# Kernel tuning notes

Measured on AMD Instinct MI355X. Metric: run time of the kernel, lower is better.

Reference implementation:

```python
"""Hybrid parallel-head-group decoder (HGRN2 | gated DeltaNet | Mamba-2 SSD | retention), one inference step over DEPTH layers.

Each layer: h = h + W_out[l] @ concat_g( gate_g * mixer_g(RMSNorm(h)) ), where all four head groups read columns of ONE
combined input projection W_in[l]. A final RMSNorm follows the last layer. 16 learned meta tokens are prepended to every
prompt sequence (positions 0..15) and dropped from y_prompt; sample sequences already hold them in their recurrent state.

Inputs:
  x_prompt       (BATCH, SEQ, D_MODEL)
  x_sample       (DEC_BATCH, DEC_SEQ, D_MODEL)      tokens at positions PAST_LEN .. PAST_LEN+DEC_SEQ-1
  state_hgrn     (DEPTH, DEC_BATCH, HG_HEADS, HEAD_DIM, HEAD_DIM)   HGRN2 state S (forget/key dim, value dim)
  state_gdn      (DEPTH, DEC_BATCH, GDN_HEADS, HEAD_DIM, HEAD_DIM)  gated-delta state S (key dim, value dim)
  state_gdn_conv (DEPTH, DEC_BATCH, CONV_W-1, GDN_CONV_DIM)         last CONV_W-1 pre-conv q/k/v rows
  state_ssd      (DEPTH, DEC_BATCH, SSD_HEADS, SSD_STATE, HEAD_DIM) SSD state h (state dim, head dim)
  state_ssd_conv (DEPTH, DEC_BATCH, CONV_W-1, SSD_CONV_DIM)         last CONV_W-1 pre-conv x/B/C rows
  state_ret      (DEPTH, DEC_BATCH, RET_HEADS, HEAD_DIM, HEAD_DIM)  retention state (key dim, value dim)
  followed by the weights (per-layer arrays stacked on a leading DEPTH axis).
Returns the tuple
  (y_prompt (BATCH, SEQ, D_MODEL), y_sample (DEC_BATCH, DEC_SEQ, D_MODEL),
   new_hgrn_p, new_gdn_p, new_gdn_conv_p, new_ssd_p, new_ssd_conv_p, new_ret_p,   shapes as the state inputs with BATCH
   new_hgrn_s, new_gdn_s, new_gdn_conv_s, new_ssd_s, new_ssd_conv_s, new_ret_s)   shapes as the state inputs (DEC_BATCH)
"""
import math
import jax, jax.numpy as jnp
from jax import lax
import numpy as np

D_MODEL = 1024
BATCH = 8
SEQ = 2048
DEPTH = 4
DEC_BATCH = 128
DEC_SEQ = 1
PAST_LEN = 16384

N_MIXERS = 4
MIX_W = D_MODEL
GROUP_W = MIX_W // N_MIXERS
HEAD_DIM = 64
HG_HEADS = GROUP_W // HEAD_DIM
GDN_HEADS = GROUP_W // HEAD_DIM
SSD_HEADS = GROUP_W // HEAD_DIM
RET_HEADS = GROUP_W // HEAD_DIM
SSD_GROUPS = 2
SSD_STATE = 128
CONV_W = 4
GDN_CONV_DIM = 3 * GROUP_W
SSD_CONV_DIM = GROUP_W + 2 * SSD_GROUPS * SSD_STATE
N_META = 16
CHUNK = 64
ROPE_BASE = 10000.0
EPS = 1e-6
TINY = 1e-30
DT_MIN = 1e-3
DT_MAX = 1e-1
QK_SCALE = HEAD_DIM ** -0.5
IN_SIZES = (GROUP_W, GROUP_W, GROUP_W, GROUP_W,
            GDN_CONV_DIM, GROUP_W, GDN_HEADS, GDN_HEADS,
            SSD_CONV_DIM, GROUP_W, SSD_HEADS,
            GROUP_W, GROUP_W, GROUP_W, GROUP_W)
IN_DIM = sum(IN_SIZES)
F32 = jnp.float32


def group_rms_norm(x, w, groups):
    b, t, width = x.shape
    xg = x.astype(F32).reshape(b, t, groups, width // groups)
    xg = xg * lax.rsqrt(jnp.mean(xg * xg, axis=-1, keepdims=True) + EPS)
    return xg.reshape(b, t, width) * w


def rms_norm(x, w):
    return group_rms_norm(x, w, 1)


def group_norm(x, w, bias, groups):
    b, t, width = x.shape
    xg = x.astype(F32).reshape(b, t, groups, width // groups)
    mu = jnp.mean(xg, axis=-1, keepdims=True)
    xc = xg - mu
    xg = xc * lax.rsqrt(jnp.mean(xc * xc, axis=-1, keepdims=True) + EPS)
    return xg.reshape(b, t, width) * w + bias


def l2_normalize(x):
    return x * lax.rsqrt(jnp.sum(x * x, axis=-1, keepdims=True) + EPS)


def to_heads(x, n):
    b, t, w = x.shape
    return x.reshape(b, t, n, w // n).transpose(0, 2, 1, 3)


def from_heads(o):
    b, h, t, d = o.shape
    return o.transpose(0, 2, 1, 3).reshape(b, t, h * d)


def to_chunks(a):
    b, h, t = a.shape[:3]
    return jnp.moveaxis(a.reshape(b, h, t // CHUNK, CHUNK, *a.shape[3:]), 2, 0)


def from_chunks(o):
    o = jnp.moveaxis(o, 0, 2)
    return o.reshape(o.shape[0], o.shape[1], -1, o.shape[-1])


def masked_exp(diff, mask):
    return jnp.where(mask, jnp.exp(jnp.where(mask, diff, 0.0)), 0.0)


def causal_conv(u, ctx, w, b=None):
    full = jnp.concatenate([ctx.astype(u.dtype), u], axis=1)
    y = lax.conv_general_dilated(full, w[:, None, :].astype(u.dtype), window_strides=(1,), padding='VALID',
                                 dimension_numbers=('NWC', 'WIO', 'NWC'), feature_group_count=u.shape[-1])
    if b is not None:
        y = y + b
    return y, full[:, full.shape[1] - (CONV_W - 1):]


def rotary(x, pos):
    half = x.shape[-1] // 2
    inv_freq = 1.0 / (ROPE_BASE ** jnp.linspace(0.0, 1.0, half, dtype=F32))
    ang = pos[:, None] * inv_freq[None, :]
    cos, sin = jnp.cos(ang), jnp.sin(ang)
    x1, x2 = x[..., :half], x[..., half:]
    return jnp.concatenate([x1 * cos - x2 * sin, x2 * cos + x1 * sin], axis=-1)


def chunk_scalar_decay(S, xs):
    q, k, v, g = xs
    c = g.shape[-1]
    G = jnp.cumsum(g, axis=-1)
    causal = jnp.tril(jnp.ones((c, c), bool))
    decay = masked_exp(G[..., :, None] - G[..., None, :], causal)
    scores = jnp.einsum('bhik,bhjk->bhij', q, k) * decay
    o = (jnp.einsum('bhij,bhjv->bhiv', scores, v)
         + jnp.einsum('bhik,bhkv->bhiv', q * jnp.exp(G)[..., None], S))
    g_last = G[..., -1:]
    S_new = (jnp.exp(g_last)[..., None] * S
             + jnp.einsum('bhjk,bhjv->bhkv', k * jnp.exp(g_last - G)[..., None], v))
    return S_new, o


def step_scalar_decay(S, xs):
    q, k, v, g = xs
    S = jnp.exp(g)[..., None, None] * S + k[..., :, None] * v[..., None, :]
    return S, jnp.einsum('bhk,bhkv->bhv', q, S)


def chunk_vector_decay(S, xs):
    q, k, v, g = xs
    c = g.shape[2]
    G = jnp.cumsum(g, axis=2)
    causal = jnp.tril(jnp.ones((c, c), bool))
    diff = G[:, :, :, None, :] - G[:, :, None, :, :]
    decay = masked_exp(diff, causal[:, :, None])
    scores = jnp.einsum('bhik,bhjk,bhijk->bhij', q, k, decay)
    o = (jnp.einsum('bhij,bhjv->bhiv', scores, v)
         + jnp.einsum('bhik,bhkv->bhiv', q * jnp.exp(G), S))
    g_last = G[:, :, -1]
    S_new = (jnp.exp(g_last)[..., None] * S
             + jnp.einsum('bhjk,bhjv->bhkv', k * jnp.exp(g_last[:, :, None] - G), v))
    return S_new, o


def step_vector_decay(S, xs):
    q, k, v, g = xs
    S = jnp.exp(g)[..., None] * S + k[..., :, None] * v[..., None, :]
    return S, jnp.einsum('bhk,bhkv->bhv', q, S)


def chunk_gated_delta(S, xs):
    q, k, v, g, beta = xs
    c = g.shape[-1]
    G = jnp.cumsum(g, axis=-1)
    causal = jnp.tril(jnp.ones((c, c), bool))
    strict = jnp.tril(jnp.ones((c, c), bool), -1)
    decay = masked_exp(G[..., :, None] - G[..., None, :], causal)
    m = jnp.where(strict, jnp.einsum('bhik,bhjk->bhij', k, k) * decay * beta[..., :, None], 0.0)
    lhs = jnp.eye(c, dtype=m.dtype) + m
    rhs = jnp.concatenate([v * beta[..., None], k * (beta * jnp.exp(G))[..., None]], axis=-1)
    sol = lax.linalg.triangular_solve(lhs, rhs, left_side=True, lower=True, unit_diagonal=True)
    dv = v.shape[-1]
    u = sol[..., :dv] - jnp.einsum('bhik,bhkv->bhiv', sol[..., dv:], S)
    qk = jnp.einsum('bhik,bhjk->bhij', q, k) * decay
    o = (jnp.einsum('bhik,bhkv->bhiv', q * jnp.exp(G)[..., None], S)
         + jnp.einsum('bhij,bhjv->bhiv', qk, u))
    g_last = G[..., -1:]
    S_new = (jnp.exp(g_last)[..., None] * S
             + jnp.einsum('bhjk,bhjv->bhkv', k * jnp.exp(g_last - G)[..., None], u))
    return S_new, o


def step_gated_delta(S, xs):
    q, k, v, g, beta = xs
    S = jnp.exp(g)[..., None, None] * S
    u = beta[..., None] * (v - jnp.einsum('bhk,bhkv->bhv', k, S))
    S = S + k[..., :, None] * u[..., None, :]
    return S, jnp.einsum('bhk,bhkv->bhv', q, S)


def run_mixer(chunk_fn, step_fn, args, S0, prompt):
    if prompt:
        S, o_meta = chunk_fn(S0, tuple(a[:, :, :N_META] for a in args))
        S, o = lax.scan(chunk_fn, S, tuple(to_chunks(a[:, :, N_META:]) for a in args))
        return S, jnp.concatenate([o_meta, from_chunks(o)], axis=2)
    S, o = lax.scan(step_fn, S0, tuple(jnp.moveaxis(a, 2, 0) for a in args))
    return S, jnp.moveaxis(o, 0, 2)


def mixer(hn, pos, w_in_l, lb, hgrn_norm_w_l, gdn_conv_w_l, gdn_a_log_l, gdn_dt_bias_l, gdn_norm_w_l,
          ssd_conv_w_l, ssd_conv_b_l, ssd_a_log_l, ssd_dt_bias_l, ssd_d_l, ssd_norm_w_l,
          ret_norm_w_l, ret_norm_b_l, w_out_l,
          s_hgrn, s_gdn, gdn_ctx, s_ssd, ssd_ctx, s_ret, prompt):
    bsz, t, _ = hn.shape
    proj = jnp.einsum('btd,de->bte', hn, w_in_l)
    offsets = [int(o) for o in np.cumsum(IN_SIZES)[:-1]]
    (a_q, a_f, a_i, a_z, b_qkv, b_z, b_a, b_b, c_xbc, c_z, c_dt,
     d_q, d_k, d_v, d_z) = jnp.split(proj, offsets, axis=-1)

    a_k = (1.0 - lb) * jax.nn.sigmoid(-a_f)
    log_f = jnp.log(jnp.maximum(lb + (1.0 - lb) * jax.nn.sigmoid(a_f), TINY))
    s_hgrn, o_a = run_mixer(chunk_vector_decay, step_vector_decay,
                            (to_heads(jax.nn.silu(a_q), HG_HEADS) * QK_SCALE, to_heads(a_k, HG_HEADS),
                             to_heads(a_i, HG_HEADS), to_heads(log_f, HG_HEADS)), s_hgrn, prompt)
    y_a = group_rms_norm(from_heads(o_a), hgrn_norm_w_l, HG_HEADS) * jax.nn.silu(a_z)

    b_conv, gdn_ctx = causal_conv(b_qkv, gdn_ctx, gdn_conv_w_l)
    b_q, b_k, b_v = jnp.split(jax.nn.silu(b_conv), 3, axis=-1)
    b_g = jnp.swapaxes(-jnp.exp(gdn_a_log_l) * jax.nn.softplus(b_a + gdn_dt_bias_l), 1, 2)
    b_beta = jnp.swapaxes(jax.nn.sigmoid(b_b), 1, 2)
    s_gdn, o_b = run_mixer(chunk_gated_delta, step_gated_delta,
                           (l2_normalize(to_heads(b_q, GDN_HEADS)) * QK_SCALE, l2_normalize(to_heads(b_k, GDN_HEADS)),
                            to_heads(b_v, GDN_HEADS), b_g, b_beta), s_gdn, prompt)
    y_b = group_rms_norm(from_heads(o_b), gdn_norm_w_l, GDN_HEADS) * jax.nn.silu(b_z)

    c_conv, ssd_ctx = causal_conv(c_xbc, ssd_ctx, ssd_conv_w_l, ssd_conv_b_l)
    c_x, c_b, c_c = jnp.split(jax.nn.silu(c_conv), [GROUP_W, GROUP_W + SSD_GROUPS * SSD_STATE], axis=-1)
    dt_h = jnp.swapaxes(jax.nn.softplus(c_dt + ssd_dt_bias_l), 1, 2)
    x_h = to_heads(c_x, SSD_HEADS)
    b_h = jnp.repeat(to_heads(c_b, SSD_GROUPS), SSD_HEADS // SSD_GROUPS, axis=1)
    c_h = jnp.repeat(to_heads(c_c, SSD_GROUPS), SSD_HEADS // SSD_GROUPS, axis=1)
    s_ssd, o_c = run_mixer(chunk_scalar_decay, step_scalar_decay,
                           (c_h, b_h, x_h * dt_h[..., None], dt_h * (-jnp.exp(ssd_a_log_l))[:, None]),
                           s_ssd, prompt)
    o_c = o_c + ssd_d_l[:, None, None] * x_h
    y_c = group_rms_norm(from_heads(o_c) * jax.nn.silu(c_z), ssd_norm_w_l, SSD_GROUPS)

    ret_log_decay = jnp.log1p(-jnp.exp2(-5.0 - jnp.arange(RET_HEADS, dtype=F32)))
    ret_g = jnp.broadcast_to(ret_log_decay[None, :, None], (bsz, RET_HEADS, t))
    s_ret, o_d = run_mixer(chunk_scalar_decay, step_scalar_decay,
                           (rotary(to_heads(d_q, RET_HEADS), pos), rotary(to_heads(d_k, RET_HEADS), pos) * QK_SCALE,
                            to_heads(d_v, RET_HEADS), ret_g), s_ret, prompt)
    y_d = group_norm(from_heads(o_d), ret_norm_w_l, ret_norm_b_l, RET_HEADS) * jax.nn.silu(d_z)

    y = jnp.concatenate([y_a, y_b, y_c, y_d], axis=-1)
    out = jnp.einsum('bte,ed->btd', y, w_out_l)
    return out, (s_hgrn, s_gdn, gdn_ctx, s_ssd, ssd_ctx, s_ret)


def zero_states(bsz):
    return (jnp.zeros((bsz, HG_HEADS, HEAD_DIM, HEAD_DIM), F32),
            jnp.zeros((bsz, GDN_HEADS, HEAD_DIM, HEAD_DIM), F32),
            jnp.zeros((bsz, CONV_W - 1, GDN_CONV_DIM), F32),
            jnp.zeros((bsz, SSD_HEADS, SSD_STATE, HEAD_DIM), F32),
            jnp.zeros((bsz, CONV_W - 1, SSD_CONV_DIM), F32),
            jnp.zeros((bsz, RET_HEADS, HEAD_DIM, HEAD_DIM), F32))


def stack_states(states, i, like):
    return jnp.stack([s[i] for s in states]).astype(like.dtype)


def setup_inputs(seed: int = 0) -> dict:
    key = jax.random.key(seed)
    ks = jax.random.split(key, 28)

    def nrm(k, shape, scale):
        return scale * jax.random.normal(k, shape, F32)

    def gain(k, shape):
        return 1.0 + 0.05 * jax.random.normal(k, shape, F32)

    def a_log(k, n):
        return jnp.log(jax.random.uniform(k, (DEPTH, n), F32, 1.0, 16.0))

    def dt_bias(k, n):
        dt = jnp.exp(jax.random.uniform(k, (DEPTH, n), F32, math.log(DT_MIN), math.log(DT_MAX)))
        return dt + jnp.log(-jnp.expm1(-dt))

    return {
        'x_prompt': nrm(ks[0], (BATCH, SEQ, D_MODEL), 1.0),
        'x_sample': nrm(ks[1], (DEC_BATCH, DEC_SEQ, D_MODEL), 1.0),
        'state_hgrn': nrm(ks[2], (DEPTH, DEC_BATCH, HG_HEADS, HEAD_DIM, HEAD_DIM), 0.5),
        'state_gdn': nrm(ks[3], (DEPTH, DEC_BATCH, GDN_HEADS, HEAD_DIM, HEAD_DIM), 0.5),
        'state_gdn_conv': nrm(ks[4], (DEPTH, DEC_BATCH, CONV_W - 1, GDN_CONV_DIM), 1.0),
        'state_ssd': nrm(ks[5], (DEPTH, DEC_BATCH, SSD_HEADS, SSD_STATE, HEAD_DIM), 0.5),
        'state_ssd_conv': nrm(ks[6], (DEPTH, DEC_BATCH, CONV_W - 1, SSD_CONV_DIM), 1.0),
        'state_ret': nrm(ks[7], (DEPTH, DEC_BATCH, RET_HEADS, HEAD_DIM, HEAD_DIM), 2.0),
        'meta_tokens': nrm(ks[8], (N_META, D_MODEL), 1.0),
        'norm_w': gain(ks[9], (DEPTH, D_MODEL)),
        'w_in': nrm(ks[10], (DEPTH, D_MODEL, IN_DIM), D_MODEL ** -0.5),
        'hgrn_lb_logits': nrm(ks[11], (DEPTH, GROUP_W), 0.5),
        'hgrn_norm_w': gain(ks[12], (DEPTH, GROUP_W)),
        'gdn_conv_w': nrm(ks[13], (DEPTH, CONV_W, GDN_CONV_DIM), CONV_W ** -0.5),
        'gdn_a_log': a_log(ks[14], GDN_HEADS),
        'gdn_dt_bias': dt_bias(ks[15], GDN_HEADS),
        'gdn_norm_w': gain(ks[16], (DEPTH, GROUP_W)),
        'ssd_conv_w': nrm(ks[17], (DEPTH, CONV_W, SSD_CONV_DIM), CONV_W ** -0.5),
        'ssd_conv_b': nrm(ks[18], (DEPTH, SSD_CONV_DIM), 0.02),
        'ssd_a_log': a_log(ks[19], SSD_HEADS),
        'ssd_dt_bias': dt_bias(ks[20], SSD_HEADS),
        'ssd_d': gain(ks[21], (DEPTH, SSD_HEADS)),
        'ssd_norm_w': gain(ks[22], (DEPTH, GROUP_W)),
        'ret_norm_w': gain(ks[23], (DEPTH, GROUP_W)),
        'ret_norm_b': nrm(ks[24], (DEPTH, GROUP_W), 0.02),
        'w_out': nrm(ks[25], (DEPTH, MIX_W, D_MODEL), MIX_W ** -0.5),
        'final_norm_w': gain(ks[26], (D_MODEL,)),
    }


def reference(x_prompt, x_sample, state_hgrn, state_gdn, state_gdn_conv, state_ssd, state_ssd_conv, state_ret,
              meta_tokens, norm_w, w_in, hgrn_lb_logits, hgrn_norm_w, gdn_conv_w, gdn_a_log, gdn_dt_bias, gdn_norm_w,
              ssd_conv_w, ssd_conv_b, ssd_a_log, ssd_dt_bias, ssd_d, ssd_norm_w, ret_norm_w, ret_norm_b,
              w_out, final_norm_w):
    bsz = x_prompt.shape[0]
    lb_w = jax.nn.softmax(hgrn_lb_logits.astype(F32), axis=0)
    lb_all = jnp.maximum(jnp.cumsum(lb_w, axis=0) - lb_w[0], 0.0)

    meta = jnp.broadcast_to(meta_tokens.astype(F32)[None], (bsz, N_META, D_MODEL))
    hp = jnp.concatenate([meta, x_prompt.astype(F32)], axis=1)
    hs = x_sample.astype(F32)
    pos_p = jnp.arange(hp.shape[1], dtype=F32)
    pos_s = PAST_LEN + jnp.arange(hs.shape[1], dtype=F32)

    st_p, st_s = [], []
    for l in range(DEPTH):
        lw = (w_in[l], lb_all[l], hgrn_norm_w[l], gdn_conv_w[l], gdn_a_log[l], gdn_dt_bias[l], gdn_norm_w[l],
              ssd_conv_w[l], ssd_conv_b[l], ssd_a_log[l], ssd_dt_bias[l], ssd_d[l], ssd_norm_w[l],
              ret_norm_w[l], ret_norm_b[l], w_out[l])
        dp, sp = mixer(rms_norm(hp, norm_w[l]), pos_p, *lw, *zero_states(bsz), True)
        hp = hp + dp
        past = tuple(a[l].astype(F32) for a in (state_hgrn, state_gdn, state_gdn_conv,
                                                 state_ssd, state_ssd_conv, state_ret))
        ds, ss = mixer(rms_norm(hs, norm_w[l]), pos_s, *lw, *past, False)
        hs = hs + ds
        st_p.append(sp)
        st_s.append(ss)

    y_prompt = rms_norm(hp[:, N_META:], final_norm_w).astype(x_prompt.dtype)
    y_sample = rms_norm(hs, final_norm_w).astype(x_sample.dtype)
    return (y_prompt, y_sample,
            stack_states(st_p, 0, state_hgrn), stack_states(st_p, 1, state_gdn),
            stack_states(st_p, 2, state_gdn_conv), stack_states(st_p, 3, state_ssd),
            stack_states(st_p, 4, state_ssd_conv), stack_states(st_p, 5, state_ret),
            stack_states(st_s, 0, state_hgrn), stack_states(st_s, 1, state_gdn),
            stack_states(st_s, 2, state_gdn_conv), stack_states(st_s, 3, state_ssd),
            stack_states(st_s, 4, state_ssd_conv), stack_states(st_s, 5, state_ret))
```

## Files before the change

kernel.hip:

```cpp
#include <hip/hip_runtime.h>
#include <hip/hip_cooperative_groups.h>
#include <cstdio>
#include <cstdint>

#define LAS __attribute__((address_space(3)))
typedef unsigned short bf16_t;
typedef short bf16x8 __attribute__((ext_vector_type(8)));
typedef float f32x4 __attribute__((ext_vector_type(4)));
typedef unsigned u32x4 __attribute__((ext_vector_type(4)));
typedef unsigned u32x2 __attribute__((ext_vector_type(2)));

constexpr int DM = 1024, NB = 8, SEQ = 2048, DEPTH = 4, DECB = 128, NMETA = 16, TP = SEQ + NMETA;
constexpr int MP = NB * TP;
constexpr int MROWS = MP + DECB;
constexpr int IN_DIM = 4108, NBIG = 4096, NSM = 12;
constexpr int PASTLEN = 16384;
constexpr float EPSF = 1e-6f;
constexpr int PC_AQ = 0, PC_AF = 256, PC_AI = 512, PC_AZ = 768, PC_BQKV = 1024, PC_BZ = 1792, PC_CXBC = 2048, PC_CZ = 2816, PC_DQ = 3072, PC_DK = 3328, PC_DV = 3584, PC_DZ = 3840;

constexpr size_t WS_BAR = 0;
constexpr size_t WS_WINT = 16384;
constexpr size_t WS_WOUTT = WS_WINT + (size_t)NBIG * DM * 2;
constexpr size_t WS_WSM = WS_WOUTT + (size_t)DM * DM * 2;
constexpr size_t WS_LB = WS_WSM + (size_t)DEPTH * NSM * DM * 4;
constexpr size_t WS_ROT = WS_LB + (size_t)DEPTH * 256 * 4;
constexpr size_t ROT_BYTES = ((size_t)(TP + 1) * 64 * 4 + 255) / 256 * 256;
constexpr size_t WS_H = WS_ROT + ROT_BYTES;
constexpr size_t WS_HB = WS_H + (size_t)MROWS * DM * 4;
constexpr size_t WS_RS = WS_HB + (size_t)MROWS * DM * 2;
constexpr size_t WS_PSM = WS_RS + (size_t)MROWS * 4;
constexpr size_t WS_PROJ = WS_PSM + (size_t)MROWS * NSM * 4;
constexpr size_t WS_Y = WS_PROJ + (size_t)MROWS * NBIG * 2;
constexpr size_t WS_E = WS_Y + (size_t)MROWS * DM * 2;
constexpr size_t WS_END = WS_E + (size_t)NB * 33 * 4 * 41728;

constexpr size_t O_YP = 0;
constexpr size_t O_YS = O_YP + (size_t)NB * SEQ * DM;
constexpr size_t O_HGRN_P = O_YS + (size_t)DECB * DM;
constexpr size_t O_GDN_P = O_HGRN_P + (size_t)DEPTH * NB * 4 * 64 * 64;
constexpr size_t O_GCONV_P = O_GDN_P + (size_t)DEPTH * NB * 4 * 64 * 64;
constexpr size_t O_SSD_P = O_GCONV_P + (size_t)DEPTH * NB * 3 * 768;
constexpr size_t O_SCONV_P = O_SSD_P + (size_t)DEPTH * NB * 4 * 128 * 64;
constexpr size_t O_RET_P = O_SCONV_P + (size_t)DEPTH * NB * 3 * 768;
constexpr size_t O_HGRN_S = O_RET_P + (size_t)DEPTH * NB * 4 * 64 * 64;
constexpr size_t O_GDN_S = O_HGRN_S + (size_t)DEPTH * DECB * 4 * 64 * 64;
constexpr size_t O_GCONV_S = O_GDN_S + (size_t)DEPTH * DECB * 4 * 64 * 64;
constexpr size_t O_SSD_S = O_GCONV_S + (size_t)DEPTH * DECB * 3 * 768;
constexpr size_t O_SCONV_S = O_SSD_S + (size_t)DEPTH * DECB * 4 * 128 * 64;
constexpr size_t O_RET_S = O_SCONV_S + (size_t)DEPTH * DECB * 3 * 768;
constexpr size_t O_END = O_RET_S + (size_t)DEPTH * DECB * 4 * 64 * 64;

struct Params {
    const float* x_prompt; const float* x_sample;
    const float* st_hgrn; const float* st_gdn; const float* st_gconv; const float* st_ssd; const float* st_sconv; const float* st_ret;
    const float* meta; const float* norm_w; const float* w_in; const float* lb_logits; const float* hgrn_norm_w;
    const float* gdn_conv_w; const float* gdn_a_log; const float* gdn_dt_bias; const float* gdn_norm_w;
    const float* ssd_conv_w; const float* ssd_conv_b; const float* ssd_a_log; const float* ssd_dt_bias; const float* ssd_d; const float* ssd_norm_w;
    const float* ret_norm_w; const float* ret_norm_b; const float* w_out; const float* final_norm_w;
    float* out; unsigned char* ws;
};

__device__ __forceinline__ float bf2f(bf16_t b) { return __uint_as_float(((unsigned)b) << 16); }
__device__ __forceinline__ bf16_t f2bf(float f) { unsigned u = __float_as_uint(f); u += 0x7FFFu + ((u >> 16) & 1u); return (bf16_t)(u >> 16); }
__device__ __forceinline__ unsigned pack_bf2(float lo, float hi) { return (unsigned)f2bf(lo) | ((unsigned)f2bf(hi) << 16); }
__device__ __forceinline__ float sigmoid_f(float x) { return 1.0f / (1.0f + __expf(-x)); }
__device__ __forceinline__ float silu_f(float x) { return x / (1.0f + __expf(-x)); }
__device__ __forceinline__ float softplus_f(float x) { return x > 20.0f ? x : log1pf(__expf(x)); }
__device__ __forceinline__ int opaque_tid() { int t = threadIdx.x; asm volatile("" : "+v"(t)); return t; }
__device__ __forceinline__ float lane_xor(float v, int k, int lane) { return __int_as_float(__builtin_amdgcn_ds_bpermute((lane ^ k) << 2, __float_as_int(v))); }
__device__ __forceinline__ float lane_up(float v, int k, int lane) { return __int_as_float(__builtin_amdgcn_ds_bpermute(((lane - k) & 63) << 2, __float_as_int(v))); }
__device__ __forceinline__ float wave_sum(float v, int lane) {
#pragma unroll
    for (int o = 32; o > 0; o >>= 1) v += lane_xor(v, o, lane);
    return v;
}


#define XB_TMO      128
#define XB_XCNT(j)  (256  + 64 * (j))
#define XB_XSUB(j)  (1280 + 64 * (j))
#define XB_XGEN(j)  (2304 + 64 * (j))
#define XB_TOP      3328
#define XB_TOPGEN   3392
#define XCD_BAR_WORDS 3456
#define XB_SPIN_CAP (1u << 22)
__device__ __forceinline__ unsigned xb_ld(unsigned* p)              { return __hip_atomic_load(p, __ATOMIC_RELAXED, __HIP_MEMORY_SCOPE_AGENT); }
__device__ __forceinline__ unsigned xb_add(unsigned* p, unsigned v) { return __hip_atomic_fetch_add(p, v, __ATOMIC_RELAXED, __HIP_MEMORY_SCOPE_AGENT); }
__device__ __forceinline__ unsigned xb_xcc_id() { return (unsigned)__builtin_amdgcn_s_getreg((3 << 11) | 20) & 0xFu; }
#define XB_SPIN(cond, bar) do { unsigned _sp = 0; while (cond) { __builtin_amdgcn_s_sleep(1); \
    if ((++_sp & 255u) == 0u) { if (xb_ld(&(bar)[XB_TMO])) break; if (_sp > XB_SPIN_CAP) { atomicAdd(&(bar)[XB_TMO], 1u); break; } } } } while (0)
struct XcdBarrier { unsigned* bar; unsigned x; volatile LAS unsigned* st; };
__device__ __forceinline__ XcdBarrier xcd_barrier_post(unsigned* bar, volatile LAS unsigned* st) {
    XcdBarrier b; b.bar = bar; b.x = xb_xcc_id(); b.st = st;
    if (threadIdx.x == 0) (void)xb_add(&bar[XB_XCNT(b.x)], 1u);
    return b;
}
__device__ __forceinline__ void xcd_barrier_complete(unsigned* bar, unsigned x, unsigned& nloc, unsigned& nx) {
    const unsigned G = gridDim.x * gridDim.y * gridDim.z;
    unsigned sum, cnt, mine, sp = 0u;
    for (;;) {
        sum = 0u; cnt = 0u; mine = 0u;
#pragma unroll
        for (unsigned j = 0; j < 16; ++j) { const unsigned c = xb_ld(&bar[XB_XCNT(j)]); sum += c; cnt += (c > 0u) ? 1u : 0u; mine = (j == x) ? c : mine; }
        if (sum == G) break;
        __builtin_amdgcn_s_sleep(1);
        if ((++sp & 255u) == 0u) { if (xb_ld(&bar[XB_TMO])) break; if (sp > XB_SPIN_CAP) { atomicAdd(&bar[XB_TMO], 1u); break; } }
    }
    nloc = mine > 0u ? mine : 1u; nx = cnt > 0u ? cnt : 1u;
}
__device__ __forceinline__ void xcd_barrier(const XcdBarrier& b0) {
    asm volatile("s_waitcnt vmcnt(0)" ::: "memory");
    __syncthreads();
    if (threadIdx.x == 0) {
        XcdBarrier b = b0; { unsigned x = xb_xcc_id(); asm volatile("" : "+s"(x)); b.x = x; }
        unsigned* bar = b.bar;
        __builtin_amdgcn_s_waitcnt(0);
        unsigned nloc = b.st[0], nx = b.st[1];
        if (nloc == 0u) { xcd_barrier_complete(bar, b.x, nloc, nx); b.st[0] = nloc; b.st[1] = nx; }
        const unsigned old = xb_add(&bar[XB_XSUB(b.x)], 1u);
        const unsigned gen = old / nloc;
        if (old + 1u == (gen + 1u) * nloc) {
            __builtin_amdgcn_fence(__ATOMIC_RELEASE, "agent");
            asm volatile("s_waitcnt vmcnt(0)" ::: "memory");
            const unsigned og = xb_add(&bar[XB_TOP], 1u);
            const unsigned tg = og / nx;
            if (og + 1u == (tg + 1u) * nx) xb_add(&bar[XB_TOPGEN], 1u);
            else XB_SPIN(xb_ld(&bar[XB_TOPGEN]) == tg, bar);
            __builtin_amdgcn_fence(__ATOMIC_ACQUIRE, "agent");
            xb_add(&bar[XB_XGEN(b.x)], 1u);
            asm volatile("s_waitcnt vmcnt(0)" ::: "memory");
        } else {
            XB_SPIN(xb_ld(&bar[XB_XGEN(b.x)]) == gen, bar);
            __builtin_amdgcn_fence(__ATOMIC_ACQUIRE, "agent");
            asm volatile("s_waitcnt vmcnt(0)" ::: "memory");
        }
    }
    __syncthreads();
}

namespace pg8 {
constexpr int BM = 256, BK = 64, HALF = 128, HTB = HALF * BK * 2, STAGE_BYTES = 8 * HTB, NXCD = 8, WGM = 8;
__host__ __device__ __forceinline__ int lds_byte(int r, int c) { const int st = (r >> 4) * 2 + (c >> 5), rr = r & 15, cc = c & 31, ob = rr * 64 + cc * 2; return st * 1024 + (ob ^ (((ob >> 9) & 1) << 5)); }
__host__ __device__ __forceinline__ void stage_rc(int b, int& R, int& C) { const int st = b / 1024, sb = b % 1024, swz = sb ^ (((sb >> 9) & 1) << 5); R = (st >> 1) * 16 + swz / 64; C = (st & 1) * 32 + (swz % 64) / 2; }
__host__ __device__ __forceinline__ int perm32(int rho) { const int n = rho >> 4, i = rho & 15; return 8 * (i >> 2) + 4 * n + (i & 3); }
struct Unit { int pm, pn; };
struct Gemm { const bf16_t* A; const bf16_t* Bt; int M, N, K; };
struct StaticOrder {
    int nM, nN, nwg, G, c;
    __host__ __device__ void init(int M, int N, int G_, int c_) { nM = M / BM; nN = N / BM; nwg = nM * nN; G = G_; c = c_; }
    __host__ __device__ bool next(int i, Unit& u) const {
        const long L = (long)i * G + c; if (L >= nwg) return false;
        int wgid = (int)L; { const int q = nwg / NXCD, r = nwg % NXCD, xcd = wgid % NXCD, off = wgid / NXCD; wgid = (xcd < r ? xcd * (q + 1) : r * (q + 1) + (xcd - r) * q) + off; }
        const int nig = WGM * nN, gid = wgid / nig, fm = gid * WGM, gsz = (nM - fm) < WGM ? (nM - fm) : WGM;
        u.pm = fm + ((wgid % nig) % gsz); u.pn = (wgid % nig) / gsz; return true;
    }
    __device__ __forceinline__ void a_ready(const Unit&) const {}
    __device__ __forceinline__ void done(const Unit&) const {}
};
typedef float f32x2_t __attribute__((ext_vector_type(2)));
typedef __bf16 bf16x2n_t __attribute__((ext_vector_type(2)));
__device__ __forceinline__ unsigned cvt_pk_bf16(float lo, float hi) { const f32x2_t f = {lo, hi}; return __builtin_bit_cast(unsigned, __builtin_convertvector(f, bf16x2n_t)); }

struct EpiProj {
    static constexpr bool PERM = true, AFTER_DRAIN = false;
    bf16_t* O; int ldc; const float* rs;
    __device__ __forceinline__ void operator()(const f32x4 (&acc)[2][2][4][2], const Unit& u, int wr, int wc, int fr, int fq) const {
        const int row0 = u.pm * BM + wr * 64 + fr; const int col0 = u.pn * BM + wc * 32 + 8 * fq;
#pragma unroll
        for (int ai = 0; ai < 2; ++ai)
#pragma unroll
            for (int m = 0; m < 4; ++m) { const int row = row0 + ai * HALF + m * 16; const float s = rs[row]; bf16_t* rowp = O + (size_t)row * ldc + col0;
#pragma unroll
                for (int bj = 0; bj < 2; ++bj) { const f32x4 v0 = acc[ai][bj][m][0] * s, v1 = acc[ai][bj][m][1] * s;
                    u32x4 w; w.x = cvt_pk_bf16(v0[0], v0[1]); w.y = cvt_pk_bf16(v0[2], v0[3]); w.z = cvt_pk_bf16(v1[0], v1[1]); w.w = cvt_pk_bf16(v1[2], v1[3]);
                    *(u32x4*)(rowp + bj * HALF) = w; } }
    }
};
struct EpiResid {
    static constexpr bool PERM = false, AFTER_DRAIN = false;
    float* C; int ldc;
    __device__ __forceinline__ void operator()(const f32x4 (&acc)[2][2][4][2], const Unit& u, int wr, int wc, int fr, int fq) const {
        const int row0 = u.pm * BM + wr * 64 + fr, col0 = u.pn * BM + wc * 32 + 4 * fq;
#pragma unroll
        for (int ai = 0; ai < 2; ++ai)
#pragma unroll
            for (int m = 0; m < 4; ++m) { float* rowp = C + (size_t)(row0 + ai * HALF + m * 16) * ldc + col0;
#pragma unroll
                for (int bj = 0; bj < 2; ++bj)
#pragma unroll
                    for (int n = 0; n < 2; ++n) { f32x4* p = (f32x4*)(rowp + bj * HALF + n * 16); *p = *p + acc[ai][bj][m][n]; } }
    }
};

template <class Epi, class Sched>
__device__ __forceinline__ void gemm_phase(LAS unsigned char* lds, const Gemm g, const Sched& S, const Epi& E) {
    const int tid = opaque_tid(), wid = __builtin_amdgcn_readfirstlane(tid >> 6), lane = tid & 63, wr = wid >> 2, wc = wid & 3, fr = lane & 15, fq = lane >> 4;
    const int K = g.K, nt = K / BK;
    unsigned voffA[2], voffB[2];
#pragma unroll
    for (int i = 0; i < 2; ++i) { int R, C; stage_rc(tid * 16 + i * 8192, R, C); const int Rb = Epi::PERM ? ((R & ~31) + perm32(R & 31)) : R;
        voffA[i] = (unsigned)(R * K + C) * 2u; voffB[i] = (unsigned)(Rb * K + C) * 2u; }
    const size_t kstep = (size_t)(BK * 2);
    const size_t hstep = (size_t)HALF * K * 2;
    const size_t tstep = 2 * hstep;
    const unsigned ldsw = (unsigned)wid * 1024u;
    const int aoff = lds_byte(wr * 64 + fr, fq * 8), boff = lds_byte(wc * 32 + fr, fq * 8);
#define PG8_SA(b, h) (((b) * 2 + (h)) * HTB)
#define PG8_SB(b, h) ((4 + (b) * 2 + (h)) * HTB)
#define PG8_STAGE(bufoff, gbase, voff) do { _Pragma("unroll") for (int _i = 0; _i < 2; ++_i) \
        __builtin_amdgcn_global_load_lds((const unsigned*)((const char*)(gbase) + (voff)[_i]), (LAS unsigned*)(lds + (bufoff) + ldsw + _i * 8192), 16, 0, 0); } while (0)
#define PG8_LDA(dst, b, h) do { _Pragma("unroll") for (int m = 0; m < 4; ++m) _Pragma("unroll") for (int k = 0; k < 2; ++k) dst[m][k] = *(const LAS bf16x8*)(lds + PG8_SA(b, h) + aoff + m * 2048 + k * 1024); } while (0)
#define PG8_LDB(dst, b, h) do { _Pragma("unroll") for (int n = 0; n < 2; ++n) _Pragma("unroll") for (int k = 0; k < 2; ++k) dst[n][k] = *(const LAS bf16x8*)(lds + PG8_SB(b, h) + boff + n * 2048 + k * 1024); } while (0)
#define PG8_MMA(ai, bj, At, Bt) do { __builtin_amdgcn_s_setprio(1); _Pragma("unroll") for (int m = 0; m < 4; ++m) _Pragma("unroll") for (int n = 0; n < 2; ++n) _Pragma("unroll") for (int k = 0; k < 2; ++k) \
        acc[ai][bj][m][n] = __builtin_amdgcn_mfma_f32_16x16x32_bf16(Bt[n][k], At[m][k], acc[ai][bj][m][n], 0, 0, 0); __builtin_amdgcn_s_setprio(0); } while (0)
#define PG8_WAIT_V(n) asm volatile("s_waitcnt vmcnt(" #n ")" ::: "memory")
#define PG8_WAIT_L(n) asm volatile("s_waitcnt lgkmcnt(" #n ")" ::: "memory")
#define PG8_BAR __builtin_amdgcn_s_barrier()
#define PG8_SCHED __builtin_amdgcn_sched_barrier(0)
    Unit cur, nxt; int ui = 0;
    if (!S.next(0, cur)) return;
    f32x4 acc[2][2][4][2];
#pragma unroll
    for (int a = 0; a < 2; ++a)
#pragma unroll
        for (int b = 0; b < 2; ++b)
#pragma unroll
            for (int m = 0; m < 4; ++m)
#pragma unroll
                for (int n = 0; n < 2; ++n) acc[a][b][m][n] = (f32x4){0.f, 0.f, 0.f, 0.f};
    bf16x8 At[4][2], B0[2][2], B1[2][2];
    const char* cA = (const char*)g.A + (size_t)cur.pm * tstep; const char* cB = (const char*)g.Bt + (size_t)cur.pn * tstep;
    S.a_ready(cur);
    PG8_STAGE(PG8_SB(0, 0), cB, voffB); PG8_STAGE(PG8_SA(0, 0), cA, voffA); PG8_STAGE(PG8_SB(0, 1), cB + hstep, voffB); PG8_STAGE(PG8_SA(0, 1), cA + hstep, voffA);
    if (wr == 1) PG8_BAR;
    PG8_WAIT_V(4); PG8_BAR;
    PG8_STAGE(PG8_SB(1, 0), cB + kstep, voffB); PG8_STAGE(PG8_SA(1, 0), cA + kstep, voffA); PG8_STAGE(PG8_SB(1, 1), cB + hstep + kstep, voffB);
    PG8_WAIT_V(6); PG8_BAR;
    for (;;) {
        const bool has_next = S.next(ui + 1, nxt);
        const char* nA = has_next ? (const char*)g.A + (size_t)nxt.pm * tstep : cA; const char* nB = has_next ? (const char*)g.Bt + (size_t)nxt.pn * tstep : cB;
        for (int t = 0; t < nt; t += 2) {
            const bool last = (t == nt - 2);
            const char* a1 = cA + (size_t)(t + 1) * kstep;
            const char* a2 = last ? nA : cA + (size_t)(t + 2) * kstep; const char* b2 = last ? nB : cB + (size_t)(t + 2) * kstep;
            const char* a3 = a2 + kstep; const char* b3 = b2 + kstep;
            if (last && has_next) S.a_ready(nxt);
            PG8_LDB(B0, 0, 0); PG8_SCHED; PG8_LDA(At, 0, 0); PG8_STAGE(PG8_SA(1, 1), a1 + hstep, voffA);
            PG8_WAIT_L(8); PG8_BAR; PG8_WAIT_L(0); PG8_MMA(0, 0, At, B0); PG8_BAR; PG8_SCHED;
            PG8_LDB(B1, 0, 1); PG8_STAGE(PG8_SB(0, 0), b2, voffB);
            PG8_BAR; PG8_WAIT_L(0); PG8_MMA(0, 1, At, B1); PG8_BAR;
            PG8_LDA(At, 0, 1); PG8_STAGE(PG8_SA(0, 0), a2, voffA);
            PG8_BAR; PG8_WAIT_L(0); PG8_MMA(1, 0, At, B0); PG8_BAR; PG8_SCHED;
            PG8_STAGE(PG8_SB(0, 1), b2 + hstep, voffB);
            PG8_WAIT_V(6); PG8_BAR; PG8_MMA(1, 1, At, B1); PG8_BAR;
            PG8_LDB(B0, 1, 0); PG8_SCHED; PG8_LDA(At, 1, 0); PG8_STAGE(PG8_SA(0, 1), a2 + hstep, voffA);
            PG8_WAIT_L(8); PG8_BAR; PG8_WAIT_L(0); PG8_MMA(0, 0, At, B0); PG8_BAR; PG8_SCHED;
            PG8_LDB(B1, 1, 1); PG8_STAGE(PG8_SB(1, 0), b3, voffB);
            PG8_BAR; PG8_WAIT_L(0); PG8_MMA(0, 1, At, B1); PG8_BAR;
            PG8_LDA(At, 1, 1); PG8_STAGE(PG8_SA(1, 0), a3, voffA);
            PG8_BAR; PG8_WAIT_L(0); PG8_MMA(1, 0, At, B0); PG8_BAR; PG8_SCHED;
            PG8_STAGE(PG8_SB(1, 1), b3 + hstep, voffB);
            PG8_WAIT_V(6); PG8_BAR; PG8_MMA(1, 1, At, B1); PG8_BAR;
        }
        if constexpr (!Epi::AFTER_DRAIN) { E(acc, cur, wr, wc, fr, fq); S.done(cur); }
        if (!has_next) break;
#pragma unroll
        for (int a = 0; a < 2; ++a)
#pragma unroll
            for (int b = 0; b < 2; ++b)
#pragma unroll
                for (int m = 0; m < 4; ++m)
#pragma unroll
                    for (int n = 0; n < 2; ++n) acc[a][b][m][n] = (f32x4){0.f, 0.f, 0.f, 0.f};
        cur = nxt; cA = nA; cB = nB; ++ui;
    }
    PG8_WAIT_V(0);
    if (wr == 0) PG8_BAR;
    PG8_BAR;
#undef PG8_SA
#undef PG8_SB
#undef PG8_STAGE
#undef PG8_LDA
#undef PG8_LDB
#undef PG8_MMA
#undef PG8_WAIT_V
#undef PG8_WAIT_L
#undef PG8_BAR
#undef PG8_SCHED
}
}

__device__ __forceinline__ int win_col(int n) { return n < 2048 ? n : (n < 3072 ? n + 8 : n + 12); }
__device__ __forceinline__ int win_smcol(int j) { return j < 8 ? 2048 + j : 3080 + (j - 8); }

__device__ __forceinline__ void convert_weights(const Params& p, int l_in, int l_out, LAS float* tile  , int tid, int blk, int nblk) {
    const int tiles_in = l_in >= 0 ? 64 * 16 : 0, tiles_out = l_out >= 0 ? 16 * 16 : 0;
    for (int t = blk; t < tiles_in + tiles_out; t += nblk) {
        const float* src; bf16_t* dst; int ld, n0, k0; const float* scale;
        if (t < tiles_in) { n0 = (t / 16) * 64; k0 = (t % 16) * 64; src = p.w_in + (size_t)l_in * DM * IN_DIM + win_col(n0); ld = IN_DIM; dst = (bf16_t*)(p.ws + WS_WINT); scale = p.norm_w + l_in * DM; }
        else { const int r = t - tiles_in; n0 = (r / 16) * 64; k0 = (r % 16) * 64; src = p.w_out + (size_t)l_out * DM * DM + n0; ld = DM; dst = (bf16_t*)(p.ws + WS_WOUTT); scale = nullptr; }
        __syncthreads();
#pragma unroll
        for (int n_ = 0; n_ < 8; ++n_) { const int e = tid + 512 * n_; const int kk = e >> 6, nn = e & 63; float v = src[(size_t)(k0 + kk) * ld + nn]; if (scale) v *= scale[k0 + kk]; tile[kk * 65 + nn] = v; }
        __syncthreads();
#pragma unroll
        for (int n_ = 0; n_ < 4; ++n_) { const int e = tid + 512 * n_; const int nn = e >> 5, kp = (e & 31) * 2; const unsigned w = pack_bf2(tile[kp * 65 + nn], tile[(kp + 1) * 65 + nn]);
            *(unsigned*)(dst + (size_t)(n0 + nn) * DM + k0 + kp) = w; }
    }
    __syncthreads();
}

__device__ void ph_prep(const Params& p_in, LAS unsigned char* lds_in, int blk, int nblk) {
    Params p = p_in; asm volatile("" : "+s"(p.ws), "+s"(p.out));
    LAS unsigned char* lds = lds_in; asm volatile("" : "+s"(lds));

    const int tid = opaque_tid();
    LAS float* tile = (LAS float*)lds;
    convert_weights(p, 0, 0, tile, tid, blk, nblk);
    for (int e = blk * 512 + tid; e < DEPTH * NSM * DM; e += nblk * 512) { const int l = e / (NSM * DM), r = e % (NSM * DM), j = r / DM, k = r % DM;
        ((float*)(p.ws + WS_WSM))[e] = p.w_in[(size_t)l * DM * IN_DIM + (size_t)k * IN_DIM + win_smcol(j)] * p.norm_w[l * DM + k]; }
    for (int c = blk * 512 + tid; c < 256; c += nblk * 512) { float lg[DEPTH], mx = -1e30f;
#pragma unroll
        for (int l = 0; l < DEPTH; ++l) { lg[l] = p.lb_logits[l * 256 + c]; mx = fmaxf(mx, lg[l]); }
        float s = 0.f;
#pragma unroll
        for (int l = 0; l < DEPTH; ++l) { lg[l] = expf(lg[l] - mx); s += lg[l]; }
        float cum = 0.f; const float w0 = lg[0] / s;
#pragma unroll
        for (int l = 0; l < DEPTH; ++l) { cum += lg[l] / s; ((float*)(p.ws + WS_LB))[l * 256 + c] = fmaxf(cum - w0, 0.f); } }
    for (int e = blk * 512 + tid; e < (TP + 1) * 32; e += nblk * 512) { const int pi = e >> 5, i = e & 31; const double pos = pi < TP ? (double)pi : (double)PASTLEN;
        const float invf = (float)(1.0 / pow(10000.0, (double)((float)i / 31.0f)));
        const double rev = pos * (double)invf * 0.15915494309189535; const float fr = (float)(rev - rint(rev));
        ((float*)(p.ws + WS_ROT))[e * 2 + 0] = __builtin_amdgcn_cosf(fr); ((float*)(p.ws + WS_ROT))[e * 2 + 1] = __builtin_amdgcn_sinf(fr); }
    float* h = (float*)(p.ws + WS_H);
    for (int e = blk * 512 + tid; e < MROWS * (DM / 4); e += nblk * 512) { const int row = e >> 8, c4 = (e & 255) * 4; const float* src;
        if (row < MP) { const int b = row / TP, t = row % TP; src = t < NMETA ? p.meta + t * DM : p.x_prompt + ((size_t)b * SEQ + (t - NMETA)) * DM; } else src = p.x_sample + (size_t)(row - MP) * DM;
        *(f32x4*)(h + (size_t)row * DM + c4) = *(const f32x4*)(src + c4); }
}

__device__ void ph_rownorm(const Params& p_in, int layer, int blk, int nblk) {
    Params p = p_in; asm volatile("" : "+s"(p.ws), "+s"(p.out));

    const int tid = opaque_tid(), wid = tid >> 6, lane = tid & 63;
    const float* h = (const float*)(p.ws + WS_H); bf16_t* hb = (bf16_t*)(p.ws + WS_HB); float* rs = (float*)(p.ws + WS_RS); float* psm = (float*)(p.ws + WS_PSM);
    const float* wsm = (const float*)(p.ws + WS_WSM) + (size_t)layer * NSM * DM;
    for (int row = blk * 8 + wid; row < MROWS; row += nblk * 8) {
        f32x4 v[4]; float ss = 0.f;
#pragma unroll
        for (int j = 0; j < 4; ++j) { v[j] = *(const f32x4*)(h + (size_t)row * DM + j * 256 + lane * 4); ss += v[j][0] * v[j][0] + v[j][1] * v[j][1] + v[j][2] * v[j][2] + v[j][3] * v[j][3]; }
        ss = wave_sum(ss, lane); const float r = rsqrtf(ss * (1.0f / DM) + EPSF);
#pragma unroll
        for (int j = 0; j < 4; ++j) { u32x2 w; w.x = pack_bf2(v[j][0], v[j][1]); w.y = pack_bf2(v[j][2], v[j][3]); *(u32x2*)(hb + (size_t)row * DM + j * 256 + lane * 4) = w; }
        float mine = 0.f;
        for (int q = 0; q < NSM; ++q) { float d = 0.f;
#pragma unroll
            for (int j = 0; j < 4; ++j) { const f32x4 w = *(const f32x4*)(wsm + q * DM + j * 256 + lane * 4); d += v[j][0] * w[0] + v[j][1] * w[1] + v[j][2] * w[2] + v[j][3] * w[3]; }
            d = wave_sum(d, lane); if (lane == q) mine = d * r; }
        if (lane < NSM) psm[(size_t)row * NSM + lane] = mine;
        if (lane == 0) rs[row] = r;
    }
}

__device__ void ph_gemm_in(const Params& p_in, int layer, LAS unsigned char* lds_in, int blk, int nblk) {
    Params p = p_in; asm volatile("" : "+s"(p.ws), "+s"(p.out));
    LAS unsigned char* lds = lds_in; asm volatile("" : "+s"(lds));

    pg8::Gemm g{(const bf16_t*)(p.ws + WS_HB), (const bf16_t*)(p.ws + WS_WINT), MROWS, NBIG, DM};
    pg8::StaticOrder S; S.init(MROWS, NBIG, nblk, blk);
    pg8::EpiProj E{(bf16_t*)(p.ws + WS_PROJ), NBIG, (const float*)(p.ws + WS_RS)};
    pg8::gemm_phase<pg8::EpiProj, pg8::StaticOrder>(lds, g, S, E);
}
__device__ void ph_gemm_out(const Params& p_in, int layer, LAS unsigned char* lds_in, int blk, int nblk) {
    Params p = p_in; asm volatile("" : "+s"(p.ws), "+s"(p.out));
    LAS unsigned char* lds = lds_in; asm volatile("" : "+s"(lds));

    pg8::Gemm g{(const bf16_t*)(p.ws + WS_Y), (const bf16_t*)(p.ws + WS_WOUTT), MROWS, DM, DM};
    pg8::StaticOrder S; S.init(MROWS, DM, nblk, blk);
    pg8::EpiResid E{(float*)(p.ws + WS_H), DM};
    pg8::gemm_phase<pg8::EpiResid, pg8::StaticOrder>(lds, g, S, E);
}

constexpr int TB = 16;
struct MixLds {
    static constexpr int QS = 0, KS = QS + TB * 128, VS = KS + TB * 128, DS = VS + TB * 128, ZS = DS + TB * 128, XS = ZS + TB * 128, OS = XS + TB * 128, BS = OS + TB * 128, SC = BS + TB * 2, END = SC + TB * 2;
};

struct SeqInfo { int row0, T, dec, b; };
__device__ __forceinline__ SeqInfo seq_info(int s) { SeqInfo q; if (s < NB) { q.row0 = s * TP; q.T = TP; q.dec = 0; q.b = s; } else { q.row0 = MP + (s - NB); q.T = 1; q.dec = 1; q.b = s - NB; } return q; }

__device__ __forceinline__ float preconv(const bf16_t* proj, const SeqInfo& q, int t, int col, const float* ctx  , int ch) {
    if (t >= 0) return bf2f(proj[(size_t)(q.row0 + t) * NBIG + col]);
    return ctx ? ctx[(3 + t) * 768 + ch] : 0.f;
}

template <int DK, int NV, bool DELTA, bool VECDEC>
__device__ __forceinline__ void recur_batch(float (&S)[DK / (64 / NV)], LAS float* L, int nb, int wid, int lane) {
    constexpr int KQ = 64 / NV, KR = DK / KQ, DVT = 8 * NV;
    const int kq = lane / NV, vv = lane % NV, vcol = wid * NV + vv, hh = vcol >> 6;
    for (int t = 0; t < nb; ++t) {
        float kk[KR], qq[KR];
#pragma unroll
        for (int i = 0; i < KR; ++i) { kk[i] = L[MixLds::KS + t * 128 + kq * KR + i]; qq[i] = L[MixLds::QS + t * 128 + kq * KR + i]; }
        const float v = L[MixLds::VS + t * 128 + vcol];
        if (DELTA) {
            const float dec = L[MixLds::DS + t * 128 + hh]; float pk = 0.f;
#pragma unroll
            for (int i = 0; i < KR; ++i) { S[i] *= dec; pk += kk[i] * S[i]; }
#pragma unroll
            for (int o = NV; o < 64; o <<= 1) pk += lane_xor(pk, o, lane);
            const float u = L[MixLds::BS + t] * (v - pk);
#pragma unroll
            for (int i = 0; i < KR; ++i) S[i] += kk[i] * u;
        } else if (VECDEC) {
#pragma unroll
            for (int i = 0; i < KR; ++i) S[i] = L[MixLds::DS + t * 128 + kq * KR + i] * S[i] + kk[i] * v;
        } else {
            const float dec = L[MixLds::DS + t * 128 + hh];
#pragma unroll
            for (int i = 0; i < KR; ++i) S[i] = dec * S[i] + kk[i] * v;
        }
        float po = 0.f;
#pragma unroll
        for (int i = 0; i < KR; ++i) po += qq[i] * S[i];
#pragma unroll
        for (int o = NV; o < 64; o <<= 1) po += lane_xor(po, o, lane);
        if (kq == 0) L[MixLds::OS + t * 128 + vcol] = po;
    }
    (void)DVT;
}

template <int MIX>
__device__ void mixer_item(const Params& p, int layer, int s, int hu  , LAS float* L) {
    constexpr int DK = MIX == 2 ? 128 : 64, NV = MIX == 2 ? 16 : 8, KQ = 64 / NV, KR = DK / KQ, DVT = 8 * NV;
    const int tid = opaque_tid(), wid = tid >> 6, lane = tid & 63;
    const SeqInfo q = seq_info(s);
    const bf16_t* proj = (const bf16_t*)(p.ws + WS_PROJ); const float* psm = (const float*)(p.ws + WS_PSM); bf16_t* y = (bf16_t*)(p.ws + WS_Y);
    const float* lb = (const float*)(p.ws + WS_LB) + layer * 256; const float* rot = (const float*)(p.ws + WS_ROT);
    const int kq = lane / NV, vv = lane % NV, vcol = wid * NV + vv, hh = vcol >> 6;
    const int head = MIX == 2 ? hu * 2 + hh : hu;
    const float* ctx = nullptr; const float* cw = nullptr;
    if (MIX == 1) { cw = p.gdn_conv_w + (size_t)layer * 4 * 768; if (q.dec) ctx = p.st_gconv + ((size_t)layer * DECB + q.b) * 3 * 768; }
    if (MIX == 2) { cw = p.ssd_conv_w + (size_t)layer * 4 * 768; if (q.dec) ctx = p.st_sconv + ((size_t)layer * DECB + q.b) * 3 * 768; }
    float S[KR];
    {
        const float* st = MIX == 0 ? p.st_hgrn : MIX == 1 ? p.st_gdn : MIX == 2 ? p.st_ssd : p.st_ret;
#pragma unroll
        for (int i = 0; i < KR; ++i) S[i] = q.dec ? st[(((size_t)layer * DECB + q.b) * 4 + head) * DK * 64 + (size_t)(kq * KR + i) * 64 + (vcol & 63)] : 0.f;
    }
    float hc0 = 0.f, hc1 = 0.f;
    if (MIX == 1) { hc0 = -__expf(p.gdn_a_log[layer * 4 + hu]); hc1 = p.gdn_dt_bias[layer * 4 + hu]; }
    if (MIX == 3) { hc0 = 1.0f - exp2f(-5.0f - (float)hu); }

    for (int t0 = 0; t0 < q.T; t0 += TB) {
        const int nb = min(TB, q.T - t0);
        __syncthreads();
        if (MIX == 0) {
            for (int e = tid; e < nb * 64; e += 512) { const int t = e >> 6, d = e & 63, c = hu * 64 + d; const bf16_t* pr = proj + (size_t)(q.row0 + t0 + t) * NBIG;
                const float aq = bf2f(pr[PC_AQ + c]), af = bf2f(pr[PC_AF + c]), ai = bf2f(pr[PC_AI + c]), az = bf2f(pr[PC_AZ + c]), l_ = lb[c];
                L[MixLds::QS + t * 128 + d] = silu_f(aq) * 0.125f; L[MixLds::KS + t * 128 + d] = (1.0f - l_) * sigmoid_f(-af); L[MixLds::DS + t * 128 + d] = l_ + (1.0f - l_) * sigmoid_f(af);
                L[MixLds::VS + t * 128 + d] = ai; L[MixLds::ZS + t * 128 + d] = az; }
        } else if (MIX == 1) {
            for (int e = tid; e < nb * 192; e += 512) { const int t = e / 192, r = e % 192, part = r >> 6, d = r & 63, ch = part * 256 + hu * 64 + d, col = PC_BQKV + ch; const int tt = t0 + t;
                float a = 0.f;
#pragma unroll
                for (int j = 0; j < 4; ++j) a += cw[j * 768 + ch] * preconv(proj, q, tt - 3 + j, col, ctx, ch);
                a = silu_f(a);
                L[(part == 0 ? MixLds::QS : part == 1 ? MixLds::KS : MixLds::VS) + t * 128 + d] = a; }
            for (int e = tid; e < nb * 64; e += 512) { const int t = e >> 6, d = e & 63; L[MixLds::ZS + t * 128 + d] = bf2f(proj[(size_t)(q.row0 + t0 + t) * NBIG + PC_BZ + hu * 64 + d]); }
            if (tid < nb) { const float* ps = psm + (size_t)(q.row0 + t0 + tid) * NSM; const float g = hc0 * softplus_f(ps[hu] + hc1);
                L[MixLds::DS + tid * 128 + 0] = __expf(g); L[MixLds::BS + tid] = sigmoid_f(ps[4 + hu]); }
            __syncthreads();
            if (tid < nb * 2) { const int t = tid >> 1, which = tid & 1; const LAS float* src = L + (which ? MixLds::KS : MixLds::QS) + t * 128; float ss = 0.f;
                for (int d = 0; d < 64; ++d) ss += src[d] * src[d];
                L[MixLds::SC + tid] = rsqrtf(ss + EPSF) * (which ? 1.0f : 0.125f); }
            __syncthreads();
            for (int e = tid; e < nb * 128; e += 512) { const int t = e >> 7, r = e & 127, which = r >> 6, d = r & 63; L[(which ? MixLds::KS : MixLds::QS) + t * 128 + d] *= L[MixLds::SC + t * 2 + which]; }
        } else if (MIX == 2) {
            if (tid < nb * 2) { const int t = tid >> 1, h2 = tid & 1, hd = hu * 2 + h2; const float dt = softplus_f(psm[(size_t)(q.row0 + t0 + t) * NSM + 8 + hd] + p.ssd_dt_bias[layer * 4 + hd]);
                L[MixLds::BS + tid] = dt; L[MixLds::DS + t * 128 + h2] = __expf(-dt * __expf(p.ssd_a_log[layer * 4 + hd])); }
            __syncthreads();
            for (int e = tid; e < nb * 384; e += 512) { const int t = e / 384, r = e % 384, part = r >> 7, j = r & 127, ch = part * 256 + hu * 128 + j, col = PC_CXBC + ch; const int tt = t0 + t;
                float a = p.ssd_conv_b[layer * 768 + ch];
#pragma unroll
                for (int jj = 0; jj < 4; ++jj) a += cw[jj * 768 + ch] * preconv(proj, q, tt - 3 + jj, col, ctx, ch);
                a = silu_f(a);
                if (part == 0) { L[MixLds::XS + t * 128 + j] = a; L[MixLds::VS + t * 128 + j] = a * L[MixLds::BS + t * 2 + (j >> 6)]; }
                else if (part == 1) L[MixLds::KS + t * 128 + j] = a; else L[MixLds::QS + t * 128 + j] = a; }
            for (int e = tid; e < nb * 128; e += 512) { const int t = e >> 7, j = e & 127; L[MixLds::ZS + t * 128 + j] = bf2f(proj[(size_t)(q.row0 + t0 + t) * NBIG + PC_CZ + hu * 128 + j]); }
        } else {
            for (int e = tid; e < nb * 32; e += 512) { const int t = e >> 5, i = e & 31; const bf16_t* pr = proj + (size_t)(q.row0 + t0 + t) * NBIG; const int pidx = q.dec ? TP : (t0 + t);
                const float cs = rot[(pidx * 32 + i) * 2], sn = rot[(pidx * 32 + i) * 2 + 1];
                const float q1 = bf2f(pr[PC_DQ + hu * 64 + i]), q2 = bf2f(pr[PC_DQ + hu * 64 + 32 + i]), k1 = bf2f(pr[PC_DK + hu * 64 + i]), k2 = bf2f(pr[PC_DK + hu * 64 + 32 + i]);
                L[MixLds::QS + t * 128 + i] = q1 * cs - q2 * sn; L[MixLds::QS + t * 128 + 32 + i] = q2 * cs + q1 * sn;
                L[MixLds::KS + t * 128 + i] = (k1 * cs - k2 * sn) * 0.125f; L[MixLds::KS + t * 128 + 32 + i] = (k2 * cs + k1 * sn) * 0.125f; }
            for (int e = tid; e < nb * 64; e += 512) { const int t = e >> 6, d = e & 63; const bf16_t* pr = proj + (size_t)(q.row0 + t0 + t) * NBIG;
                L[MixLds::VS + t * 128 + d] = bf2f(pr[PC_DV + hu * 64 + d]); L[MixLds::ZS + t * 128 + d] = bf2f(pr[PC_DZ + hu * 64 + d]); }
            if (tid < nb) L[MixLds::DS + tid * 128] = hc0;
        }
        __syncthreads();
        recur_batch<DK, NV, MIX == 1, MIX == 0>(S, L, nb, wid, lane);
        __syncthreads();
        for (int t = wid; t < nb; t += 8) {
            const size_t yrow = (size_t)(q.row0 + t0 + t) * DM;
            if (MIX == 0 || MIX == 1) { const float o = L[MixLds::OS + t * 128 + lane]; const float ms = wave_sum(o * o, lane) * (1.0f / 64.0f);
                const float w = (MIX == 0 ? p.hgrn_norm_w : p.gdn_norm_w)[layer * 256 + hu * 64 + lane];
                y[yrow + (MIX == 0 ? 0 : 256) + hu * 64 + lane] = f2bf(o * rsqrtf(ms + EPSF) * w * silu_f(L[MixLds::ZS + t * 128 + lane])); }
            else if (MIX == 2) { float u[2]; float ss = 0.f;
#pragma unroll
                for (int r = 0; r < 2; ++r) { const int j = lane + 64 * r; const float o = L[MixLds::OS + t * 128 + j] + p.ssd_d[layer * 4 + hu * 2 + r] * L[MixLds::XS + t * 128 + j]; u[r] = o * silu_f(L[MixLds::ZS + t * 128 + j]); ss += u[r] * u[r]; }
                const float sc = rsqrtf(wave_sum(ss, lane) * (1.0f / 128.0f) + EPSF);
#pragma unroll
                for (int r = 0; r < 2; ++r) { const int j = lane + 64 * r; y[yrow + 512 + hu * 128 + j] = f2bf(u[r] * sc * p.ssd_norm_w[layer * 256 + hu * 128 + j]); } }
            else { const float o = L[MixLds::OS + t * 128 + lane]; const float mu = wave_sum(o, lane) * (1.0f / 64.0f); const float dv = o - mu; const float var = wave_sum(dv * dv, lane) * (1.0f / 64.0f);
                const int c = hu * 64 + lane;
                y[yrow + 768 + c] = f2bf((dv * rsqrtf(var + EPSF) * p.ret_norm_w[layer * 256 + c] + p.ret_norm_b[layer * 256 + c]) * silu_f(L[MixLds::ZS + t * 128 + lane])); }
        }
    }
    {
        float* so = p.out + (q.dec ? (MIX == 0 ? O_HGRN_S : MIX == 1 ? O_GDN_S : MIX == 2 ? O_SSD_S : O_RET_S) : (MIX == 0 ? O_HGRN_P : MIX == 1 ? O_GDN_P : MIX == 2 ? O_SSD_P : O_RET_P));
        const int nbt = q.dec ? DECB : NB;
#pragma unroll
        for (int i = 0; i < KR; ++i) so[(((size_t)layer * nbt + q.b) * 4 + head) * DK * 64 + (size_t)(kq * KR + i) * 64 + (vcol & 63)] = S[i];
    }
    if (MIX == 1 || MIX == 2) {
        float* co = p.out + (q.dec ? (MIX == 1 ? O_GCONV_S : O_SCONV_S) : (MIX == 1 ? O_GCONV_P : O_SCONV_P)) + ((size_t)layer * (q.dec ? DECB : NB) + q.b) * 3 * 768;
        const int nch = MIX == 1 ? 192 : 384;
        for (int e = tid; e < 3 * nch; e += 512) { const int r = e / nch, c = e % nch; int ch;
            if (MIX == 1) ch = (c >> 6) * 256 + hu * 64 + (c & 63); else ch = (c >> 7) * 256 + hu * 128 + (c & 127);
            co[r * 768 + ch] = preconv(proj, q, q.T - 3 + r, (MIX == 1 ? PC_BQKV : PC_CXBC) + ch, ctx, ch); }
    }
    (void)DVT;
}

constexpr int NCHUNK = 33;
constexpr int LDP = 72;
constexpr int LDP2 = 136;
constexpr int OSP = 68;
typedef short bf16x4 __attribute__((ext_vector_type(4)));
__device__ __forceinline__ f32x4 mfma16(bf16x8 a, bf16x8 b, f32x4 c) { return __builtin_amdgcn_mfma_f32_16x16x32_bf16(a, b, c, 0, 0, 0); }
__device__ __forceinline__ float fexp2(float x) { return __builtin_amdgcn_exp2f(x); }
__device__ __forceinline__ bf16x8 frag_ld(const LAS bf16_t* t, int pitch, int row, int col) { return *(const LAS bf16x8*)(t + row * pitch + col); }
__device__ __forceinline__ bf16x8 frag_ld_perm(const LAS bf16_t* t, int pitch, int row, int k0, int q) {
    const bf16x4 lo = *(const LAS bf16x4*)(t + row * pitch + k0 + 4 * q), hi = *(const LAS bf16x4*)(t + row * pitch + k0 + 16 + 4 * q);
    return __builtin_shufflevector(lo, hi, 0, 1, 2, 3, 4, 5, 6, 7);
}
__device__ __forceinline__ bf16x8 pack_acc2(const f32x4& a, const f32x4& b) {
    u32x4 w; w.x = pg8::cvt_pk_bf16(a[0], a[1]); w.y = pg8::cvt_pk_bf16(a[2], a[3]); w.z = pg8::cvt_pk_bf16(b[0], b[1]); w.w = pg8::cvt_pk_bf16(b[2], b[3]);
    return __builtin_bit_cast(bf16x8, w);
}
__device__ __forceinline__ void st_bf4(LAS bf16_t* dst, const f32x4& v) { u32x2 w; w.x = pg8::cvt_pk_bf16(v[0], v[1]); w.y = pg8::cvt_pk_bf16(v[2], v[3]); *(LAS u32x2*)dst = w; }
__device__ __forceinline__ void unpack_bf8(const u32x4& w, float* a) { const unsigned x[4] = {w.x, w.y, w.z, w.w};
#pragma unroll
    for (int k = 0; k < 4; ++k) { a[2 * k] = __uint_as_float(x[k] << 16); a[2 * k + 1] = __uint_as_float(x[k] & 0xffff0000u); } }
__device__ __forceinline__ u32x4 pack_bf8(const float* a) { u32x4 w; w.x = pg8::cvt_pk_bf16(a[0], a[1]); w.y = pg8::cvt_pk_bf16(a[2], a[3]); w.z = pg8::cvt_pk_bf16(a[4], a[5]); w.w = pg8::cvt_pk_bf16(a[6], a[7]); return w; }

constexpr size_t HR_QF = 0, HR_OI = 8192, HR_DS = 16384, HR_VEC = 24576, HR_UNIT = 25088;
constexpr size_t SS_QF = 0, SS_HEAD = 16384  , SS_VEC = 65536  , SS_UNIT = 66560;
constexpr size_t GD_U = 0, GD_W = 8192, GD_Q = 16384, GD_P = 24576, GD_K = 32768, GD_VEC = 40960, GD_UNIT = 41728;
constexpr size_t YOFF_R = 37748736;
static_assert((size_t)NB * NCHUNK * 2 * SS_UNIT <= YOFF_R && YOFF_R + (size_t)NB * NCHUNK * 4 * HR_UNIT <= (size_t)NB * SEQ * DM * 4 && (size_t)NB * NCHUNK * 4 * HR_UNIT <= (size_t)MROWS * DM * 2 && (size_t)NB * NCHUNK * 4 * GD_UNIT == WS_END - WS_E, "scratch map");
__device__ __forceinline__ unsigned char* rec_hgrn(const Params& p, int b, int c, int h) { return p.ws + WS_HB + (size_t)((b * NCHUNK + c) * 4 + h) * HR_UNIT; }
__device__ __forceinline__ unsigned char* rec_ret(const Params& p, int b, int c, int h) { return (unsigned char*)(p.out + O_YP) + YOFF_R + (size_t)((b * NCHUNK + c) * 4 + h) * HR_UNIT; }
__device__ __forceinline__ unsigned char* rec_gdn(const Params& p, int b, int c, int h) { return p.ws + WS_E + (size_t)((b * NCHUNK + c) * 4 + h) * GD_UNIT; }
__device__ __forceinline__ unsigned char* rec_ssd(const Params& p, int b, int c, int g) { return (unsigned char*)(p.out + O_YP) + (size_t)((b * NCHUNK + c) * 2 + g) * SS_UNIT; }
__device__ __forceinline__ bf16x8 frag_scale(const bf16x8& f, const float (&sc)[8]) { const u32x4 w = __builtin_bit_cast(u32x4, f); float a[8]; unpack_bf8(w, a);
#pragma unroll
    for (int e = 0; e < 8; ++e) a[e] *= sc[e];
    return __builtin_bit_cast(bf16x8, pack_bf8(a)); }
__device__ __forceinline__ void st_acc_bf4(unsigned char* dst, const f32x4& v) { u32x2 w; w.x = pg8::cvt_pk_bf16(v[0], v[1]); w.y = pg8::cvt_pk_bf16(v[2], v[3]); *(u32x2*)dst = w; }
__device__ __forceinline__ f32x4 ld_acc_bf4(const unsigned char* src) { const u32x2 w = *(const u32x2*)src; return (f32x4){__uint_as_float(w.x << 16), __uint_as_float(w.x & 0xffff0000u), __uint_as_float(w.y << 16), __uint_as_float(w.y & 0xffff0000u)}; }

template <int NR> struct Raw192 {
    static constexpr int NP = NR * 24, PPT = (NP + 511) / 512;
    u32x4 pc[PPT]; float sv[2];
    __device__ __forceinline__ void load(const bf16_t* projb, int tfirst, int col0, int col1, int col2, int tid) {
#pragma unroll
        for (int k = 0; k < PPT; ++k) { const int id = min(tid + 512 * k, NP - 1), row = id / 24, seg = id % 24, part = seg >> 3, t = tfirst + row;
            const u32x4 v = *(const u32x4*)(projb + (size_t)max(t, 0) * NBIG + (part == 0 ? col0 : part == 1 ? col1 : col2) + (seg & 7) * 8);
            pc[k] = t >= 0 ? v : (u32x4){0u, 0u, 0u, 0u}; }
    }
    __device__ __forceinline__ void to_lds(LAS bf16_t* T  , int tid) const {
#pragma unroll
        for (int k = 0; k < PPT; ++k) { const int id = tid + 512 * k; if (id < NP) *(LAS u32x4*)(T + (id / 24) * 192 + (id % 24) * 8) = pc[k]; }
    }
};
__device__ __forceinline__ void unit_bch(int v, int& b, int& c, int& h) { b = v / (NCHUNK * 4); c = (v >> 2) % NCHUNK; h = v & 3; }

struct RetRaw { Raw192<64> q; u32x4 rt[2];
    __device__ __forceinline__ void load(const Params& p, int v, int tid) { int b, c, h; unit_bch(v, b, c, h); const int t0 = 64 * c - 48;
        q.load((const bf16_t*)(p.ws + WS_PROJ) + (size_t)(b * TP) * NBIG, t0, PC_DQ + h * 64, PC_DK + h * 64, PC_DV + h * 64, tid);
#pragma unroll
        for (int k = 0; k < 2; ++k) { const int id = tid + 512 * k, row = id >> 4, sg = id & 15; rt[k] = *(const u32x4*)((const float*)(p.ws + WS_ROT) + (size_t)max(t0 + row, 0) * 64 + sg * 4); } }
};
struct RetLds { static constexpr int QS = 0, KS = QS + 64 * LDP * 2, KT = KS + 64 * LDP * 2, VT = KT + 64 * LDP * 2, VH = VT + 64 * LDP * 2, PS = VH + 64 * LDP * 2, RAW = PS + 64 * LDP * 2, ROT = RAW + 64 * 192 * 2, END = ROT + 64 * 64 * 4; };
__device__ void ret_pre_unit(const Params& p, int layer, int v_this, int v_next, RetRaw& RR, LAS unsigned char* lds) {
    int b, c, hu; unit_bch(v_this, b, c, hu);
    const int tid = opaque_tid(), wid = tid >> 6, lane = tid & 63, fq = lane >> 4, fc = lane & 15;
    LAS bf16_t* Qs = (LAS bf16_t*)(lds + RetLds::QS); LAS bf16_t* Ks = (LAS bf16_t*)(lds + RetLds::KS); LAS bf16_t* KT = (LAS bf16_t*)(lds + RetLds::KT);
    LAS bf16_t* VT = (LAS bf16_t*)(lds + RetLds::VT); LAS bf16_t* VH = (LAS bf16_t*)(lds + RetLds::VH); LAS bf16_t* Ps = (LAS bf16_t*)(lds + RetLds::PS);
    LAS bf16_t* RawT = (LAS bf16_t*)(lds + RetLds::RAW); LAS float* RotT = (LAS float*)(lds + RetLds::ROT);
    const float lg2 = log2f(1.0f - exp2f(-5.0f - (float)hu));
    const int i0 = c == 0 ? 48 : 0, nlast = 64 - i0;
    unsigned char* rec = rec_ret(p, b, c, hu);
    __syncthreads();
    RR.q.to_lds(RawT, tid);
#pragma unroll
    for (int k = 0; k < 2; ++k) *(LAS u32x4*)(RotT + (tid + 512 * k) * 4) = RR.rt[k];
    if (v_next >= 0) RR.load(p, v_next, tid);
    __syncthreads();
#pragma unroll
    for (int n_ = 0; n_ < 4; ++n_) { const int e = tid + 512 * n_; const int i = e >> 5, d = e & 31; float qa, qb, ka, kb;
        { const LAS bf16_t* pr = RawT + i * 192; const float cs = RotT[i * 64 + 2 * d], sn = RotT[i * 64 + 2 * d + 1];
            const float q1 = bf2f(pr[d]), q2 = bf2f(pr[32 + d]), k1 = bf2f(pr[64 + d]), k2 = bf2f(pr[96 + d]);
            const float mk = i >= i0 ? 1.0f : 0.0f;
            qa = (q1 * cs - q2 * sn) * mk; qb = (q2 * cs + q1 * sn) * mk; ka = (k1 * cs - k2 * sn) * (0.125f * mk); kb = (k2 * cs + k1 * sn) * (0.125f * mk); }
        Qs[i * LDP + d] = f2bf(qa); Qs[i * LDP + 32 + d] = f2bf(qb); Ks[i * LDP + d] = f2bf(ka); Ks[i * LDP + 32 + d] = f2bf(kb);
        KT[d * LDP + i] = f2bf(ka); KT[(d + 32) * LDP + i] = f2bf(kb); }
#pragma unroll
    for (int n_ = 0; n_ < 8; ++n_) { const int e = tid + 512 * n_; const int i = e >> 6, d = e & 63;
        float v = bf2f(RawT[i * 192 + 128 + d]); v = i >= i0 ? v : 0.f; const float vh = v * fexp2((float)(63 - i) * lg2);
        VT[d * LDP + i] = f2bf(v); VH[d * LDP + i] = f2bf(vh); }
    __syncthreads();
#pragma unroll
    for (int tt = 0; tt < 2; ++tt) { const int t = wid * 2 + tt, I = t >> 2, J = t & 3; f32x4 acc = (f32x4){0.f, 0.f, 0.f, 0.f};
        if (J <= I) {
#pragma unroll
            for (int s = 0; s < 2; ++s) acc = mfma16(frag_ld(Ks, LDP, 16 * J + fc, 32 * s + 8 * fq), frag_ld(Qs, LDP, 16 * I + fc, 32 * s + 8 * fq), acc); }
        const int i = 16 * I + fc;
#pragma unroll
        for (int r = 0; r < 4; ++r) { const int j = 16 * J + 4 * fq + r; acc[r] = (j <= i && j >= i0) ? acc[r] * fexp2((float)(i - j) * lg2) : 0.f; }
        st_bf4(Ps + i * LDP + 16 * J + 4 * fq, acc); }
    __syncthreads();
    { const int w = wid & 3; bf16x8 bb[2];
#pragma unroll
        for (int s = 0; s < 2; ++s) bb[s] = frag_ld(wid < 4 ? VT : VH, LDP, 16 * w + fc, 32 * s + 8 * fq);
        const LAS bf16_t* At = wid < 4 ? Ps : KT; unsigned char* dst = rec + (wid < 4 ? HR_OI : HR_DS);
#pragma unroll
        for (int m = 0; m < 4; ++m) { f32x4 acc = (f32x4){0.f, 0.f, 0.f, 0.f};
#pragma unroll
            for (int s = 0; s < 2; ++s) acc = mfma16(frag_ld(At, LDP, 16 * m + fc, 32 * s + 8 * fq), bb[s], acc);
            st_acc_bf4(dst + ((size_t)(w * 4 + m) * 64 + lane) * 8, acc); }
        { const float eg = fexp2((float)max(16 * (wid >> 1) + fc - i0 + 1, 0) * lg2); const float sc[8] = {eg, eg, eg, eg, eg, eg, eg, eg};
            *(bf16x8*)(rec + HR_QF + ((size_t)wid * 64 + lane) * 16) = frag_scale(frag_ld_perm(Qs, LDP, 16 * (wid >> 1) + fc, 32 * (wid & 1), fq), sc); }
        if (tid < 64) { float* gv = (float*)(rec + HR_VEC); gv[64 + tid] = fexp2((float)nlast * lg2); } }
}

struct HgLds { static constexpr int LS = 0  , KR = LS + 16384  , QR = KR + 16384  , QT = QR + 16384, QH = QT + 64 * LDP * 2, KT = QH + 64 * LDP * 2  ,
    KHT = KT + 160 * LDP * 2, VT = KHT + 64 * LDP * 2, PS = VT + 64 * LDP * 2, AV = PS + 64 * LDP * 2, RAW = AV + 256, END = RAW + 64 * 192 * 2; };
struct HgRaw { Raw192<64> q;
    __device__ __forceinline__ void load(const Params& p, int v, int tid) { int b, c, h; unit_bch(v, b, c, h);
        q.load((const bf16_t*)(p.ws + WS_PROJ) + (size_t)(b * TP) * NBIG, 64 * c - 48, PC_AQ + h * 64, PC_AF + h * 64, PC_AI + h * 64, tid); }
};
__device__ void hgrn_pre_unit(const Params& p, int layer, int v_this, int v_next, HgRaw& RR, LAS unsigned char* lds) {
    int b, c, hu; unit_bch(v_this, b, c, hu);
    const int tid = opaque_tid(), wid = tid >> 6, lane = tid & 63, fq = lane >> 4, fc = lane & 15;
    LAS float* Ls = (LAS float*)(lds + HgLds::LS); LAS float* Kr = (LAS float*)(lds + HgLds::KR); LAS float* Qr = (LAS float*)(lds + HgLds::QR);
    LAS bf16_t* Qt = (LAS bf16_t*)(lds + HgLds::QT); LAS bf16_t* Qh = (LAS bf16_t*)(lds + HgLds::QH); LAS bf16_t* Kt = (LAS bf16_t*)(lds + HgLds::KT); LAS bf16_t* KhT = (LAS bf16_t*)(lds + HgLds::KHT);
    LAS bf16_t* VT = (LAS bf16_t*)(lds + HgLds::VT); LAS bf16_t* Ps = (LAS bf16_t*)(lds + HgLds::PS); LAS float* Av = (LAS float*)(lds + HgLds::AV);
    LAS bf16_t* RawT = (LAS bf16_t*)(lds + HgLds::RAW);
    const float lbv = ((const float*)(p.ws + WS_LB))[layer * 256 + hu * 64 + lane];
    const int i0 = c == 0 ? 48 : 0;
    unsigned char* rec = rec_hgrn(p, b, c, hu);
    __syncthreads();
    RR.q.to_lds(RawT, tid);
    if (v_next >= 0) RR.load(p, v_next, tid);
    __syncthreads();
    if (wid < 4) { float acc = 0.f; float afr[16];
#pragma unroll
        for (int ii = 0; ii < 16; ++ii) { const int i = 16 * wid + ii; afr[ii] = bf2f(RawT[i * 192 + 64 + lane]); }
#pragma unroll
        for (int ii = 0; ii < 16; ++ii) { const int i = 16 * wid + ii; float kk;
            { float af = afr[ii]; af = fminf(fmaxf(af, -30.f), 30.f);
                const float e = __expf(-af), sg = __builtin_amdgcn_rcpf(1.0f + e); const float f = lbv + (1.0f - lbv) * sg; const bool ok = i >= i0; kk = ok ? (1.0f - lbv) * e * sg : 0.f; acc += ok ? __log2f(fmaxf(f, 1e-30f)) : 0.f; }
            Ls[i * 64 + lane] = acc; Kr[i * 64 + lane] = kk; } }
    else {
#pragma unroll
        for (int n_ = 0; n_ < 16; ++n_) { const int e = tid - 256 + 256 * n_; const int i = e >> 6, d = e & 63;
            const LAS bf16_t* pr = RawT + i * 192; float q = silu_f(bf2f(pr[d])) * 0.125f, v = bf2f(pr[128 + d]); if (i < i0) { q = 0.f; v = 0.f; }
            Qr[i * 64 + d] = q; VT[d * LDP + i] = f2bf(v); } }
    __syncthreads();
#pragma unroll 2
    for (int n_ = 0; n_ < 8; ++n_) { const int e = tid + 512 * n_; const int i = e >> 6, d = e & 63, I = i >> 4;
        const float T0 = Ls[15 * 64 + d], T1 = Ls[31 * 64 + d], T2 = Ls[47 * 64 + d], T3 = Ls[63 * 64 + d];
        const float Bi = I == 0 ? 0.f : I == 1 ? T0 : I == 2 ? T0 + T1 : T0 + T1 + T2; const float Li = Ls[i * 64 + d], Gi = Bi + Li, Gl = T0 + T1 + T2 + T3;
        const float q = Qr[i * 64 + d], k = Kr[i * 64 + d];
        Qt[i * LDP + d] = f2bf(q * fexp2(Li)); Qh[i * LDP + d] = f2bf(q * fexp2(Gi)); KhT[d * LDP + i] = f2bf(k * fexp2(Gl - Gi));
        float Bp = Bi;
        Kt[((I == 0 ? 0 : I == 1 ? 16 : I == 2 ? 48 : 96) + i) * LDP + d] = f2bf(k * fexp2(Bp - Gi));
        if (I <= 0) { Bp = T0; Kt[(16 + i) * LDP + d] = f2bf(k * fexp2(Bp - Gi)); }
        if (I <= 1) { Bp = T0 + T1; Kt[(48 + i) * LDP + d] = f2bf(k * fexp2(Bp - Gi)); }
        if (I <= 2) { Bp = T0 + T1 + T2; Kt[(96 + i) * LDP + d] = f2bf(k * fexp2(Bp - Gi)); }
        if (i == 0) Av[d] = fexp2(Gl); }
    __syncthreads();
#pragma unroll
    for (int tt = 0; tt < 2; ++tt) { const int t = wid * 2 + tt, I = t >> 2, J = t & 3; f32x4 acc = (f32x4){0.f, 0.f, 0.f, 0.f};
        if (J <= I) { const int kb = (I == 0 ? 0 : I == 1 ? 16 : I == 2 ? 48 : 96) + 16 * J;
#pragma unroll
            for (int s = 0; s < 2; ++s) acc = mfma16(frag_ld(Kt, LDP, kb + fc, 32 * s + 8 * fq), frag_ld(Qt, LDP, 16 * I + fc, 32 * s + 8 * fq), acc); }
        const int i = 16 * I + fc;
#pragma unroll
        for (int r = 0; r < 4; ++r) { const int j = 16 * J + 4 * fq + r; acc[r] = (j <= i) ? acc[r] : 0.f; }
        st_bf4(Ps + i * LDP + 16 * J + 4 * fq, acc); }
    __syncthreads();
    { const int w = wid & 3; bf16x8 bb[2];
#pragma unroll
        for (int s = 0; s < 2; ++s) bb[s] = frag_ld(VT, LDP, 16 * w + fc, 32 * s + 8 * fq);
        const LAS bf16_t* At = wid < 4 ? Ps : KhT; unsigned char* dst = rec + (wid < 4 ? HR_OI : HR_DS);
#pragma unroll
        for (int m = 0; m < 4; ++m) { f32x4 acc = (f32x4){0.f, 0.f, 0.f, 0.f};
#pragma unroll
            for (int s = 0; s < 2; ++s) acc = mfma16(frag_ld(At, LDP, 16 * m + fc, 32 * s + 8 * fq), bb[s], acc);
            st_acc_bf4(dst + ((size_t)(w * 4 + m) * 64 + lane) * 8, acc); }
        *(bf16x8*)(rec + HR_QF + ((size_t)wid * 64 + lane) * 16) = frag_ld_perm(Qh, LDP, 16 * (wid >> 1) + fc, 32 * (wid & 1), fq);
        if (tid < 64) { float* gv = (float*)(rec + HR_VEC); gv[64 + tid] = Av[tid]; } }
}

struct SsdLds { static constexpr int CS = 0, BS = CS + 64 * LDP2 * 2, BT = BS + 64 * LDP2 * 2, XS = BT + 128 * LDP * 2, VT = XS + 64 * LDP2 * 2  , VH = VT + 2 * 64 * LDP * 2, PS = VH + 2 * 64 * LDP * 2  ,
    DT = PS + 67 * 384 * 2  , GV = DT + 512, END = GV + 512; };
constexpr int SSD_NPIECE = 67 * 48;
struct SsRaw { u32x4 raw[7]; float psmv;
    __device__ __forceinline__ void load(const Params& p, int t, int tid) { const int b = t / (NCHUNK * 2), c = (t >> 1) % NCHUNK, gg = t & 1, t0 = 64 * c - 48;
        const bf16_t* projb = (const bf16_t*)(p.ws + WS_PROJ) + (size_t)(b * TP) * NBIG;
#pragma unroll
        for (int k = 0; k < 7; ++k) { const int id = min(tid + 512 * k, SSD_NPIECE - 1), row = id / 48, seg = id % 48, tt = t0 - 3 + row;
            const u32x4 v = *(const u32x4*)(projb + (size_t)max(tt, 0) * NBIG + PC_CXBC + (seg >> 4) * 256 + gg * 128 + (seg & 15) * 8);
            raw[k] = tt >= 0 ? v : (u32x4){0u, 0u, 0u, 0u}; }
        psmv = ((const float*)(p.ws + WS_PSM))[(size_t)(b * TP + max(t0 + (tid & 63), 0)) * NSM + 8 + gg * 2 + ((tid >> 6) & 1)]; }
};
__device__ void ssd_pre_unit(const Params& p, int layer, int t_this, int t_next, SsRaw& RR, LAS unsigned char* lds) {
    const int b = t_this / (NCHUNK * 2), c = (t_this >> 1) % NCHUNK, gg = t_this & 1;
    const int tid = opaque_tid(), wid = tid >> 6, lane = tid & 63, fq = lane >> 4, fc = lane & 15;
    LAS bf16_t* Cs = (LAS bf16_t*)(lds + SsdLds::CS); LAS bf16_t* Bs = (LAS bf16_t*)(lds + SsdLds::BS); LAS bf16_t* BT = (LAS bf16_t*)(lds + SsdLds::BT); LAS bf16_t* Xs = (LAS bf16_t*)(lds + SsdLds::XS);
    LAS bf16_t* VT = (LAS bf16_t*)(lds + SsdLds::VT); LAS bf16_t* VH = (LAS bf16_t*)(lds + SsdLds::VH); LAS bf16_t* Ps = (LAS bf16_t*)(lds + SsdLds::PS); LAS bf16_t* RawT = Ps;
    LAS float* DTv = (LAS float*)(lds + SsdLds::DT); LAS float* Gv = (LAS float*)(lds + SsdLds::GV);
    const bf16_t* projb = (const bf16_t*)(p.ws + WS_PROJ) + (size_t)(b * TP) * NBIG; const float* psmb = (const float*)(p.ws + WS_PSM) + (size_t)(b * TP) * NSM;
    const float* cw = p.ssd_conv_w + (size_t)layer * 4 * 768; const float* cb = p.ssd_conv_b + (size_t)layer * 768;
    constexpr float L2E = 1.4426950408889634f;
    const int hh = wid >> 2, ws = wid & 3;
    const int i0 = c == 0 ? 48 : 0, t0 = 64 * c - 48;
    unsigned char* rec = rec_ssd(p, b, c, gg);
    const float psmv = RR.psmv;
    __syncthreads();
    if (wid < 2) { const int hd = gg * 2 + wid;
        float dt = softplus_f(psmv + p.ssd_dt_bias[layer * 4 + hd]); dt = lane >= i0 ? dt : 0.f;
        float G = -dt * __expf(p.ssd_a_log[layer * 4 + hd]) * L2E;
#pragma unroll
        for (int o = 1; o < 64; o <<= 1) { const float t = lane_up(G, o, lane); if (lane >= o) G += t; }
        DTv[wid * 64 + lane] = dt; Gv[wid * 64 + lane] = G; }
#pragma unroll
    for (int k = 0; k < 7; ++k) { const int id = tid + 512 * k; if (id < SSD_NPIECE) *(LAS u32x4*)(RawT + (id / 48) * 384 + (id % 48) * 8) = RR.raw[k]; }
    if (t_next >= 0) RR.load(p, t_next, tid);
    __syncthreads();
#pragma unroll 1
    for (int n = 0; n < 3; ++n) { const int e = tid + 512 * n, ch = e % 384, tr = e / 384, part = ch >> 7, j = ch & 127, chf = part * 256 + gg * 128 + j;
        const float w0 = cw[chf], w1 = cw[768 + chf], w2 = cw[2 * 768 + chf], w3 = cw[3 * 768 + chf], bias = cb[chf];
#pragma unroll
        for (int hf = 0; hf < 2; ++hf) { const int ib = 16 * tr + 8 * hf; float a[8], rw[11];
#pragma unroll
            for (int ii = 0; ii < 11; ++ii) rw[ii] = bf2f(RawT[(ib + ii) * 384 + ch]);
#pragma unroll
            for (int ii = 0; ii < 8; ++ii) { a[ii] = silu_f(bias + w0 * rw[ii] + w1 * rw[ii + 1] + w2 * rw[ii + 2] + w3 * rw[ii + 3]); if (ib + ii < i0) a[ii] = 0.f; }
            if (part == 0) { const int h2 = j >> 6, d = j & 63; const float gl = Gv[h2 * 64 + 63]; float xh[8];
#pragma unroll
                for (int ii = 0; ii < 8; ++ii) { const int i = ib + ii; Xs[i * LDP2 + j] = f2bf(a[ii]); a[ii] *= DTv[h2 * 64 + i]; xh[ii] = a[ii] * fexp2(gl - Gv[h2 * 64 + i]); }
                *(LAS u32x4*)(VT + (h2 * 64 + d) * LDP + ib) = pack_bf8(a); *(LAS u32x4*)(VH + (h2 * 64 + d) * LDP + ib) = pack_bf8(xh); }
            else if (part == 1) {
#pragma unroll
                for (int ii = 0; ii < 8; ++ii) Bs[(ib + ii) * LDP2 + j] = f2bf(a[ii]);
                *(LAS u32x4*)(BT + j * LDP + ib) = pack_bf8(a); }
            else {
#pragma unroll
                for (int ii = 0; ii < 8; ++ii) Cs[(ib + ii) * LDP2 + j] = f2bf(a[ii]); } } }
    __syncthreads();
#pragma unroll
    for (int tt = 0; tt < 2; ++tt) { const int t = wid * 2 + tt, I = t >> 2, J = t & 3; f32x4 acc = (f32x4){0.f, 0.f, 0.f, 0.f};
        if (J <= I) {
#pragma unroll
            for (int s = 0; s < 4; ++s) acc = mfma16(frag_ld(Bs, LDP2, 16 * J + fc, 32 * s + 8 * fq), frag_ld(Cs, LDP2, 16 * I + fc, 32 * s + 8 * fq), acc); }
        const int i = 16 * I + fc;
#pragma unroll
        for (int h2 = 0; h2 < 2; ++h2) { f32x4 pv; const float gi = Gv[h2 * 64 + i];
#pragma unroll
            for (int r = 0; r < 4; ++r) { const int j = 16 * J + 4 * fq + r; pv[r] = (j <= i && j >= i0) ? acc[r] * fexp2(gi - Gv[h2 * 64 + j]) : 0.f; }
            st_bf4(Ps + (h2 * 64 + i) * LDP + 16 * J + 4 * fq, pv); } }
    __syncthreads();
    { bf16x8 bv[2], bh[2]; unsigned char* hrec = rec + SS_HEAD + (size_t)hh * 24576; const float dsk = p.ssd_d[layer * 4 + gg * 2 + hh];
#pragma unroll
        for (int s = 0; s < 2; ++s) { bv[s] = frag_ld(VT, LDP, hh * 64 + 16 * ws + fc, 32 * s + 8 * fq); bh[s] = frag_ld(VH, LDP, hh * 64 + 16 * ws + fc, 32 * s + 8 * fq); }
#pragma unroll
        for (int mi = 0; mi < 4; ++mi) { f32x4 o1 = (f32x4){0.f, 0.f, 0.f, 0.f};
#pragma unroll
            for (int s = 0; s < 2; ++s) o1 = mfma16(frag_ld(Ps, LDP, hh * 64 + 16 * mi + fc, 32 * s + 8 * fq), bv[s], o1);
#pragma unroll
            for (int r = 0; r < 4; ++r) o1[r] += dsk * bf2f(Xs[(16 * mi + 4 * fq + r) * LDP2 + hh * 64 + 16 * ws + fc]);
            st_acc_bf4(hrec + ((size_t)(ws * 4 + mi) * 64 + lane) * 8, o1); }
#pragma unroll
        for (int m = 0; m < 8; ++m) { f32x4 d = (f32x4){0.f, 0.f, 0.f, 0.f};
#pragma unroll
            for (int s = 0; s < 2; ++s) d = mfma16(frag_ld(BT, LDP, 16 * m + fc, 32 * s + 8 * fq), bh[s], d);
            st_acc_bf4(hrec + 8192 + ((size_t)(ws * 8 + m) * 64 + lane) * 8, d); }
#pragma unroll
        for (int x = 0; x < 2; ++x) { const int sl = wid * 2 + x; *(bf16x8*)(rec + SS_QF + ((size_t)sl * 64 + lane) * 16) = frag_ld_perm(Cs, LDP2, 16 * (sl >> 2) + fc, 32 * (sl & 3), fq); }
        if (tid < 128) { float* gv = (float*)(rec + SS_VEC + (size_t)(tid >> 6) * 512); gv[tid & 63] = fexp2(Gv[tid]); if ((tid & 63) == 0) gv[64] = fexp2(Gv[(tid >> 6) * 64 + 63]); } }
}

struct GdLds { static constexpr int QF = 0, KF = 16384, VF = 32768, QN = 49152, KN = QN + 64 * LDP * 2, KNT = KN + 64 * LDP * 2, NM = KNT + 64 * LDP * 2, QK = NM + 64 * LDP * 2, WT = QK + 64 * LDP * 2,
    MD = WT + 64 * LDP * 2  , TD = MD + 4096  , GV = TD + 2048, BV = GV + 256, RAW = BV + 256, END = RAW + 67 * 192 * 2; };
struct GdRaw { Raw192<67> q;
    __device__ __forceinline__ void load(const Params& p, int v, int tid) { int b, c, h; unit_bch(v, b, c, h); const int t0 = 64 * c - 48;
        q.load((const bf16_t*)(p.ws + WS_PROJ) + (size_t)(b * TP) * NBIG, t0 - 3, PC_BQKV + h * 64, PC_BQKV + 256 + h * 64, PC_BQKV + 512 + h * 64, tid);
        const float* ps = (const float*)(p.ws + WS_PSM) + (size_t)(b * TP + max(t0 + (tid & 63), 0)) * NSM; q.sv[0] = ps[h]; q.sv[1] = ps[4 + h]; }
};
__device__ void gdn_pre_unit(const Params& p, int layer, int v_this, int v_next, GdRaw& RR, LAS unsigned char* lds) {
    int b, c, hu; unit_bch(v_this, b, c, hu);
    const int tid = opaque_tid(), wid = tid >> 6, lane = tid & 63, fq = lane >> 4, fc = lane & 15;
    LAS float* Qf = (LAS float*)(lds + GdLds::QF); LAS float* Kf = (LAS float*)(lds + GdLds::KF); LAS float* Vf = (LAS float*)(lds + GdLds::VF);
    LAS bf16_t* Qn = (LAS bf16_t*)(lds + GdLds::QN); LAS bf16_t* Kn = (LAS bf16_t*)(lds + GdLds::KN); LAS bf16_t* KnT = (LAS bf16_t*)(lds + GdLds::KNT);
    LAS bf16_t* NM = (LAS bf16_t*)(lds + GdLds::NM); LAS bf16_t* QK = (LAS bf16_t*)(lds + GdLds::QK); LAS bf16_t* Wt = (LAS bf16_t*)(lds + GdLds::WT);
    LAS float* MD = (LAS float*)(lds + GdLds::MD); LAS bf16_t* TD = (LAS bf16_t*)(lds + GdLds::TD); LAS float* Gv = (LAS float*)(lds + GdLds::GV); LAS float* Bv = (LAS float*)(lds + GdLds::BV);
    LAS bf16_t* RawT = (LAS bf16_t*)(lds + GdLds::RAW);
    const float* cw = p.gdn_conv_w + (size_t)layer * 4 * 768;
    unsigned char* gd = rec_gdn(p, b, c, hu);
    constexpr float L2E = 1.4426950408889634f;
    const int i0 = c == 0 ? 48 : 0;
    const float sva = RR.q.sv[0], svb = RR.q.sv[1];
    __syncthreads();
    RR.q.to_lds(RawT, tid);
    if (v_next >= 0) RR.load(p, v_next, tid);
    __syncthreads();
    if (wid == 0) {
        float g = -__expf(p.gdn_a_log[layer * 4 + hu]) * softplus_f(sva + p.gdn_dt_bias[layer * 4 + hu]) * L2E, be = sigmoid_f(svb); if (lane < i0) { g = 0.f; be = 0.f; }
#pragma unroll
        for (int o = 1; o < 64; o <<= 1) { const float t = lane_up(g, o, lane); if (lane >= o) g += t; }
        Gv[lane] = g; Bv[lane] = be; }
#pragma unroll
    for (int n_ = 0; n_ < 3; ++n_) { const int e = tid + 512 * n_; const int ch = e % 192, tr = e / 192, part = ch >> 6, d = ch & 63, chf = part * 256 + hu * 64 + d;
        const float w0 = cw[chf], w1 = cw[768 + chf], w2 = cw[2 * 768 + chf], w3 = cw[3 * 768 + chf];
        float raw[11];
#pragma unroll
        for (int ii = 0; ii < 11; ++ii) raw[ii] = bf2f(RawT[(8 * tr + ii) * 192 + ch]);
        LAS float* dst = part == 0 ? Qf : part == 1 ? Kf : Vf;
#pragma unroll
        for (int ii = 0; ii < 8; ++ii) { const int i = 8 * tr + ii;
            float a = silu_f(w0 * raw[ii] + w1 * raw[ii + 1] + w2 * raw[ii + 2] + w3 * raw[ii + 3]); if (i < i0) a = 0.f;
            dst[i * 64 + d] = a; } }
    __syncthreads();
    { const int ri = tid >> 3, sg = tid & 7; float q[8], k[8], sq = 0.f, sk = 0.f;
#pragma unroll
        for (int x = 0; x < 8; ++x) { q[x] = Qf[ri * 64 + sg * 8 + x]; k[x] = Kf[ri * 64 + sg * 8 + x]; sq += q[x] * q[x]; sk += k[x] * k[x]; }
        sq += lane_xor(sq, 1, lane); sq += lane_xor(sq, 2, lane); sq += lane_xor(sq, 4, lane); sk += lane_xor(sk, 1, lane); sk += lane_xor(sk, 2, lane); sk += lane_xor(sk, 4, lane);
        const float rq = rsqrtf(sq + EPSF) * 0.125f, rk = rsqrtf(sk + EPSF);
#pragma unroll
        for (int x = 0; x < 8; ++x) { q[x] *= rq; k[x] *= rk; Kf[ri * 64 + sg * 8 + x] = k[x]; KnT[(sg * 8 + x) * LDP + ri] = f2bf(k[x]); }
        *(LAS u32x4*)(Qn + ri * LDP + sg * 8) = pack_bf8(q); *(LAS u32x4*)(Kn + ri * LDP + sg * 8) = pack_bf8(k); }
    __syncthreads();
#pragma unroll
    for (int tt = 0; tt < 2; ++tt) { const int t = wid * 2 + tt, I = t >> 2, J = t & 3; f32x4 a1 = (f32x4){0.f, 0.f, 0.f, 0.f}, a2 = (f32x4){0.f, 0.f, 0.f, 0.f};
        if (J <= I) {
#pragma unroll
            for (int s = 0; s < 2; ++s) { const bf16x8 kj = frag_ld(Kn, LDP, 16 * J + fc, 32 * s + 8 * fq); a1 = mfma16(kj, frag_ld(Kn, LDP, 16 * I + fc, 32 * s + 8 * fq), a1); a2 = mfma16(kj, frag_ld(Qn, LDP, 16 * I + fc, 32 * s + 8 * fq), a2); } }
        const int i = 16 * I + fc; const float gi = Gv[i], bi = Bv[i]; f32x4 nm, qk;
#pragma unroll
        for (int r = 0; r < 4; ++r) { const int j = 16 * J + 4 * fq + r; const float dec = j <= i ? fexp2(gi - Gv[j]) : 0.f; const float mm = j < i ? a1[r] * dec * bi : 0.f; nm[r] = -mm; qk[r] = a2[r] * dec;
            if (J == I) MD[(I * 16 + fc) * 16 + 4 * fq + r] = mm; }
        st_bf4(NM + i * LDP + 16 * J + 4 * fq, nm); st_bf4(QK + i * LDP + 16 * J + 4 * fq, qk); }
    __syncthreads();
    if (wid == 0) { const int I = fq, cc = fc; float x[16];
#pragma unroll
        for (int i = 0; i < 16; ++i) { float acc = (i == cc) ? 1.0f : 0.0f;
#pragma unroll
            for (int j = 0; j < i; ++j) acc -= MD[(I * 16 + i) * 16 + j] * x[j];
            x[i] = acc; TD[(I * 16 + i) * 16 + cc] = f2bf(acc); } }
    __syncthreads();
    const int isW = wid >> 2, ws = wid & 3, colx = 16 * ws + fc;
    const LAS float* rhs = isW ? Kf : Vf;
    f32x4 X[4];
    const f32x4 zero4 = (f32x4){0.f, 0.f, 0.f, 0.f};
#pragma unroll
    for (int I = 0; I < 4; ++I) { f32x4 acc;
#pragma unroll
        for (int r = 0; r < 4; ++r) { const int j = 16 * I + 4 * fq + r; const float sc = Bv[j] * (isW ? fexp2(Gv[j]) : 1.0f); acc[r] = sc * rhs[j * 64 + colx]; }
        if (I >= 1) acc = mfma16(frag_ld_perm(NM, LDP, 16 * I + fc, 0, fq), pack_acc2(X[0], I > 1 ? X[1] : zero4), acc);
        if (I == 3) acc = mfma16(frag_ld_perm(NM, LDP, 48 + fc, 32, fq), pack_acc2(X[2], zero4), acc);
        const bf16x4 tlo = *(const LAS bf16x4*)(TD + (I * 16 + fc) * 16 + 4 * fq); const bf16x4 z4 = (bf16x4){0, 0, 0, 0};
        X[I] = mfma16(__builtin_shufflevector(tlo, z4, 0, 1, 2, 3, 4, 5, 6, 7), pack_acc2(acc, zero4), zero4); }
    if (!isW) {
#pragma unroll
        for (int m = 0; m < 4; ++m) st_acc_bf4(gd + GD_U + ((size_t)(ws * 4 + m) * 64 + lane) * 8, X[m]); }
    else {
#pragma unroll
        for (int m = 0; m < 4; ++m)
#pragma unroll
            for (int r = 0; r < 4; ++r) Wt[(16 * m + 4 * fq + r) * LDP + colx] = f2bf(-X[m][r]); }
    __syncthreads();
    { const int tsel = wid >> 1; const LAS bf16_t* tile = tsel == 0 ? Wt : tsel == 1 ? Qn : tsel == 2 ? QK : KnT; unsigned char* dst = gd + (tsel == 0 ? GD_W : tsel == 1 ? GD_Q : tsel == 2 ? GD_P : GD_K);
#pragma unroll
        for (int x = 0; x < 4; ++x) { const int sl = (wid & 1) * 4 + x, m = sl >> 1, s = sl & 1; bf16x8 f = frag_ld_perm(tile, LDP, 16 * m + fc, 32 * s, fq);
            if (tsel == 1) { const float eg = fexp2(Gv[16 * m + fc]); const float sc[8] = {eg, eg, eg, eg, eg, eg, eg, eg}; f = frag_scale(f, sc); }
            if (tsel == 3) { float sc[8];
#pragma unroll
                for (int e = 0; e < 8; ++e) sc[e] = fexp2(Gv[63] - Gv[32 * s + 16 * (e >> 2) + 4 * fq + (e & 3)]);
                f = frag_scale(f, sc); }
            *(bf16x8*)(dst + ((size_t)sl * 64 + lane) * 16) = f; } }
    if (tid == 0) { float* gv = (float*)(gd + GD_VEC); gv[128] = fexp2(Gv[63]); }
}

template <int MIX> struct SeqRegs {
    static constexpr int DK = MIX == 2 ? 128 : 64, NT = DK / 16;
    u32x2 oi[4]; u32x2 ds[MIX == 1 ? 1 : NT]; f32x4 eg[MIX == 2 ? 4 : 1]; f32x4 al[MIX == 0 ? 4 : 1];
    __device__ __forceinline__ void load(const Params& p, int b, int c, int hd, int ws, int lane, int fq) {
        const unsigned char* base = MIX == 2 ? rec_ssd(p, b, c, hd >> 1) : MIX == 0 ? rec_hgrn(p, b, c, hd) : MIX == 1 ? rec_gdn(p, b, c, hd) : rec_ret(p, b, c, hd);
        const unsigned char* o = MIX == 2 ? base + SS_HEAD + (size_t)(hd & 1) * 24576 : MIX == 1 ? base + GD_U : base + HR_OI;
        const unsigned char* d = MIX == 2 ? o + 8192 : base + HR_DS; const float* gv = (const float*)(MIX == 2 ? base + SS_VEC + (size_t)(hd & 1) * 512 : MIX == 1 ? base + GD_VEC : base + HR_VEC);
#pragma unroll
        for (int mi = 0; mi < 4; ++mi) { oi[mi] = *(const u32x2*)(o + ((size_t)(ws * 4 + mi) * 64 + lane) * 8); if (MIX == 2) eg[mi] = *(const f32x4*)(gv + 16 * mi + 4 * fq); }
        if (MIX != 1) {
#pragma unroll
            for (int m = 0; m < NT; ++m) ds[m] = *(const u32x2*)(d + ((size_t)(ws * NT + m) * 64 + lane) * 8); }
#pragma unroll
        for (int m = 0; m < (MIX == 0 ? 4 : 1); ++m) al[m] = MIX == 0 ? *(const f32x4*)(gv + 64 + 16 * m + 4 * fq) : (f32x4){gv[MIX == 1 ? 128 : 64], 0.f, 0.f, 0.f};
    }
};
__device__ __forceinline__ f32x4 unpack_acc(const u32x2& w) { return (f32x4){__uint_as_float(w.x << 16), __uint_as_float(w.x & 0xffff0000u), __uint_as_float(w.y << 16), __uint_as_float(w.y & 0xffff0000u)}; }
template <int MIX>
__device__ void seq_item(const Params& p, int layer, int b_in, int hd_in, LAS unsigned char* lds) {
    constexpr int DK = MIX == 2 ? 128 : 64, NT = DK / 16, NS = DK / 32;
    constexpr int NFS = MIX == 2 ? 16 : MIX == 1 ? 32 : 8, FPW = NFS / 4;
    constexpr int YC = MIX == 0 ? 0 : MIX == 1 ? 256 : MIX == 2 ? 512 : 768;
    const int b = __builtin_amdgcn_readfirstlane(b_in), hd = __builtin_amdgcn_readfirstlane(hd_in);
    const int tid = opaque_tid(), wid = __builtin_amdgcn_readfirstlane(tid >> 6), lane = tid & 63, fq = lane >> 4, fc = lane & 15;
    const int ws = wid & 3; const bool cw = wid < 4;
    const int fs0 = (wid & 3) * FPW;
    LAS unsigned char* FS = lds;
    bf16_t* yb = (bf16_t*)(p.ws + WS_Y) + (size_t)(b * TP) * DM + YC + hd * 64 + 16 * ws + fc;
    auto fbase = [&](int c) -> const unsigned char* { return MIX == 2 ? rec_ssd(p, b, c, hd >> 1) + SS_QF : MIX == 1 ? rec_gdn(p, b, c, hd) + GD_W : (MIX == 0 ? rec_hgrn(p, b, c, hd) : rec_ret(p, b, c, hd)) + HR_QF; };
    f32x4 S[NT];
#pragma unroll
    for (int m = 0; m < NT; ++m) S[m] = (f32x4){0.f, 0.f, 0.f, 0.f};
    const f32x4 zero4 = (f32x4){0.f, 0.f, 0.f, 0.f};
    SeqRegs<MIX> R; bf16x8 fr[FPW];
    if (cw) R.load(p, b, 0, hd, ws, lane, fq);
    else { const unsigned char* f0 = fbase(0); const unsigned char* f1 = fbase(1);
#pragma unroll
        for (int x = 0; x < FPW; ++x) fr[x] = *(const bf16x8*)(f0 + ((size_t)(fs0 + x) * 64 + lane) * 16);
#pragma unroll
        for (int x = 0; x < FPW; ++x) *(LAS bf16x8*)(FS + ((size_t)(fs0 + x) * 64 + lane) * 16) = fr[x];
#pragma unroll
        for (int x = 0; x < FPW; ++x) fr[x] = *(const bf16x8*)(f1 + ((size_t)(fs0 + x) * 64 + lane) * 16); }
    __syncthreads();
    for (int c = 0; c < NCHUNK; ++c) {
        const int i0 = c == 0 ? 48 : 0, t0 = 64 * c - 48, cn = min(c + 1, NCHUNK - 1);
        const LAS unsigned char* Fc = FS + (size_t)((c & 1) * NFS) * 1024 + lane * 16;
        if (cw) {
            bf16x8 Sb[NS];
#pragma unroll
            for (int s = 0; s < NS; ++s) Sb[s] = pack_acc2(S[2 * s], S[2 * s + 1]);
            if (MIX == 1) {
                bf16x8 ub[2]; f32x4 u[4];
#pragma unroll
                for (int m = 0; m < 4; ++m) { u[m] = unpack_acc(R.oi[m]);
#pragma unroll
                    for (int s = 0; s < 2; ++s) u[m] = mfma16(*(const LAS bf16x8*)(Fc + (m * 2 + s) * 1024), Sb[s], u[m]); }
#pragma unroll
                for (int s = 0; s < 2; ++s) ub[s] = pack_acc2(u[2 * s], u[2 * s + 1]);
#pragma unroll
                for (int mi = 0; mi < 4; ++mi) { f32x4 o = zero4;
#pragma unroll
                    for (int s = 0; s < 2; ++s) { o = mfma16(*(const LAS bf16x8*)(Fc + (16 + mi * 2 + s) * 1024), ub[s], o); o = mfma16(*(const LAS bf16x8*)(Fc + (8 + mi * 2 + s) * 1024), Sb[s], o); }
#pragma unroll
                    for (int r = 0; r < 4; ++r) { const int i = 16 * mi + 4 * fq + r; if (i >= i0) yb[(size_t)(t0 + i) * DM] = f2bf(o[r]); } }
                const float al = R.al[0][0];
#pragma unroll
                for (int m = 0; m < 4; ++m) { S[m] = S[m] * al;
#pragma unroll
                    for (int s = 0; s < 2; ++s) S[m] = mfma16(*(const LAS bf16x8*)(Fc + (24 + m * 2 + s) * 1024), ub[s], S[m]); }
            } else {
#pragma unroll
                for (int mi = 0; mi < 4; ++mi) { f32x4 o2 = zero4;
#pragma unroll
                    for (int s = 0; s < NS; ++s) o2 = mfma16(*(const LAS bf16x8*)(Fc + (mi * NS + s) * 1024), Sb[s], o2);
                    const f32x4 o1 = unpack_acc(R.oi[mi]);
#pragma unroll
                    for (int r = 0; r < 4; ++r) { const int i = 16 * mi + 4 * fq + r; if (i >= i0) yb[(size_t)(t0 + i) * DM] = f2bf(o1[r] + (MIX == 2 ? R.eg[MIX == 2 ? mi : 0][r] : 1.0f) * o2[r]); } }
#pragma unroll
                for (int m = 0; m < NT; ++m) { const f32x4 d = unpack_acc(R.ds[MIX == 1 ? 0 : m]);
#pragma unroll
                    for (int r = 0; r < 4; ++r) S[m][r] = (MIX == 0 ? R.al[MIX == 0 ? (m & 3) : 0][r] : R.al[0][0]) * S[m][r] + d[r]; }
            }
            R.load(p, b, cn, hd, ws, lane, fq);
        } else {
            const unsigned char* f2 = fbase(min(c + 2, NCHUNK - 1));
#pragma unroll
            for (int x = 0; x < FPW; ++x) *(LAS bf16x8*)(FS + ((size_t)(((c + 1) & 1) * NFS + fs0 + x) * 64 + lane) * 16) = fr[x];
#pragma unroll
            for (int x = 0; x < FPW; ++x) fr[x] = *(const bf16x8*)(f2 + ((size_t)(fs0 + x) * 64 + lane) * 16);
        }
        __syncthreads();
    }
    if (cw) { float* so = p.out + (MIX == 0 ? O_HGRN_P : MIX == 1 ? O_GDN_P : MIX == 2 ? O_SSD_P : O_RET_P) + (((size_t)layer * NB + b) * 4 + hd) * (DK * 64);
#pragma unroll
        for (int m = 0; m < NT; ++m)
#pragma unroll
            for (int r = 0; r < 4; ++r) so[(16 * m + 4 * fq + r) * 64 + 16 * ws + fc] = S[m][r]; }
    if (MIX == 1 || (MIX == 2 && (hd & 1) == 0)) { const bf16_t* projb = (const bf16_t*)(p.ws + WS_PROJ) + (size_t)(b * TP) * NBIG;
        float* co = p.out + (MIX == 1 ? O_GCONV_P : O_SCONV_P) + ((size_t)layer * NB + b) * 3 * 768; constexpr int NC = MIX == 1 ? 192 : 384;
        for (int e = tid; e < 3 * NC; e += 512) { const int r = e / NC, ch = e % NC, chf = MIX == 1 ? (ch >> 6) * 256 + hd * 64 + (ch & 63) : (ch >> 7) * 256 + (hd >> 1) * 128 + (ch & 127);
            co[r * 768 + chf] = bf2f(projb[(size_t)(TP - 3 + r) * NBIG + (MIX == 1 ? PC_BQKV : PC_CXBC) + chf]); } }
}

__device__ void ph_post(const Params& p_in, int layer, int blk, int nblk) {
    Params p = p_in; asm volatile("" : "+s"(p.ws), "+s"(p.out));
    const int tid = opaque_tid(), wid = tid >> 6, lane = tid & 63;
    const bf16_t* proj = (const bf16_t*)(p.ws + WS_PROJ); bf16_t* y = (bf16_t*)(p.ws + WS_Y);
    for (int t = blk * 8 + wid; t < MP * 2; t += nblk * 8) { const int row = t >> 1, half = t & 1, ch = half * 512 + lane * 8;
        const int kind = half * 2 + (lane >> 5), cl = (lane & 31) * 8;
        const u32x4 ow = *(const u32x4*)(y + (size_t)row * DM + ch);
        const u32x4 zw = *(const u32x4*)(proj + (size_t)row * NBIG + (kind == 0 ? PC_AZ : kind == 1 ? PC_BZ : kind == 2 ? PC_CZ : PC_DZ) + cl);
        const float* nwp = (kind == 0 ? p.hgrn_norm_w : kind == 1 ? p.gdn_norm_w : kind == 2 ? p.ssd_norm_w : p.ret_norm_w) + layer * 256 + cl;
        const f32x4 w0 = *(const f32x4*)nwp, w1 = *(const f32x4*)(nwp + 4);
        float o[8], z[8]; unpack_bf8(ow, o); unpack_bf8(zw, z);
        const float nw[8] = {w0[0], w0[1], w0[2], w0[3], w1[0], w1[1], w1[2], w1[3]};
        if (kind == 2) {
            float q = 0.f;
#pragma unroll
            for (int k = 0; k < 8; ++k) { o[k] *= silu_f(z[k]); q += o[k] * o[k]; }
            q += lane_xor(q, 1, lane); q += lane_xor(q, 2, lane); q += lane_xor(q, 4, lane); q += lane_xor(q, 8, lane);
            const float rstd = rsqrtf(q * (1.0f / 128.0f) + EPSF);
#pragma unroll
            for (int k = 0; k < 8; ++k) o[k] *= rstd * nw[k];
        } else if (kind == 3) {
            const float* nbp = p.ret_norm_b + layer * 256 + cl; const f32x4 b0 = *(const f32x4*)nbp, b1 = *(const f32x4*)(nbp + 4); const float nb[8] = {b0[0], b0[1], b0[2], b0[3], b1[0], b1[1], b1[2], b1[3]};
            float s = 0.f;
#pragma unroll
            for (int k = 0; k < 8; ++k) s += o[k];
            s += lane_xor(s, 1, lane); s += lane_xor(s, 2, lane); s += lane_xor(s, 4, lane); const float mu = s * (1.0f / 64.0f); float q = 0.f;
#pragma unroll
            for (int k = 0; k < 8; ++k) { o[k] -= mu; q += o[k] * o[k]; }
            q += lane_xor(q, 1, lane); q += lane_xor(q, 2, lane); q += lane_xor(q, 4, lane); const float rstd = rsqrtf(q * (1.0f / 64.0f) + EPSF);
#pragma unroll
            for (int k = 0; k < 8; ++k) o[k] = (o[k] * rstd * nw[k] + nb[k]) * silu_f(z[k]);
        } else {
            float q = 0.f;
#pragma unroll
            for (int k = 0; k < 8; ++k) q += o[k] * o[k];
            q += lane_xor(q, 1, lane); q += lane_xor(q, 2, lane); q += lane_xor(q, 4, lane); const float rstd = rsqrtf(q * (1.0f / 64.0f) + EPSF);
#pragma unroll
            for (int k = 0; k < 8; ++k) o[k] = o[k] * rstd * nw[k] * silu_f(z[k]);
        }
        *(u32x4*)(y + (size_t)row * DM + ch) = pack_bf8(o);
    }
}

constexpr int N_MU = 14;
__device__ void ph_pre(const Params& p_in, int layer, LAS unsigned char* lds_in, int blk, int nblk) {
    Params p = p_in; asm volatile("" : "+s"(p.ws), "+s"(p.out));
    LAS unsigned char* lds = lds_in; asm volatile("" : "+s"(lds));
    const int tid = opaque_tid();
    convert_weights(p, layer + 1 < DEPTH ? layer + 1 : -1, layer, (LAS float*)lds, tid, blk, nblk);
    { GdRaw R; int v = blk; if (v < NB * NCHUNK * 4) R.load(p, v, tid);
        for (; v < NB * NCHUNK * 4; v += nblk) gdn_pre_unit(p, layer, v, v + nblk < NB * NCHUNK * 4 ? v + nblk : -1, R, lds); }
    { SsRaw R; int t = (blk + 224) % nblk; if (t < NB * NCHUNK * 2) R.load(p, t, tid);
        for (; t < NB * NCHUNK * 2; t += nblk) ssd_pre_unit(p, layer, t, t + nblk < NB * NCHUNK * 2 ? t + nblk : -1, R, lds); }
    { HgRaw R; int v = (blk + 192) % nblk; if (v < NB * NCHUNK * 4) R.load(p, v, tid);
        for (; v < NB * NCHUNK * 4; v += nblk) hgrn_pre_unit(p, layer, v, v + nblk < NB * NCHUNK * 4 ? v + nblk : -1, R, lds); }
    { RetRaw R; int v = (blk + 160) % nblk; if (v < NB * NCHUNK * 4) R.load(p, v, tid);
        for (; v < NB * NCHUNK * 4; v += nblk) ret_pre_unit(p, layer, v, v + nblk < NB * NCHUNK * 4 ? v + nblk : -1, R, lds); }
}
__device__ void ph_seq(const Params& p_in, int layer, LAS unsigned char* lds_in, int blk, int nblk) {
    Params p = p_in; asm volatile("" : "+s"(p.ws), "+s"(p.out));
    LAS unsigned char* lds = lds_in; asm volatile("" : "+s"(lds));
    LAS float* L = (LAS float*)lds;
    if (blk < 128) { const int b = blk >> 4, k = blk & 15;
        if (k < 4) seq_item<2>(p, layer, b, k, lds); else if (k < 8) seq_item<1>(p, layer, b, k - 4, lds); else if (k < 12) seq_item<0>(p, layer, b, k - 8, lds); else seq_item<3>(p, layer, b, k - 12, lds); }
    else for (int d = blk - 128; d < DECB * N_MU; d += nblk - 128) { const int s = NB + d / N_MU, mu = d % N_MU;
        if (mu < 4) mixer_item<0>(p, layer, s, mu, L); else if (mu < 8) mixer_item<1>(p, layer, s, mu - 4, L); else if (mu < 10) mixer_item<2>(p, layer, s, mu - 8, L); else mixer_item<3>(p, layer, s, mu - 10, L); }
}

__device__ void ph_final(const Params& p_in, int blk, int nblk) {
    Params p = p_in; asm volatile("" : "+s"(p.ws), "+s"(p.out));

    const int tid = opaque_tid(), wid = tid >> 6, lane = tid & 63;
    const float* h = (const float*)(p.ws + WS_H);
    for (int row = blk * 8 + wid; row < MROWS; row += nblk * 8) {
        float* dst;
        if (row < MP) { const int b = row / TP, t = row % TP; if (t < NMETA) continue; dst = p.out + O_YP + ((size_t)b * SEQ + (t - NMETA)) * DM; } else dst = p.out + O_YS + (size_t)(row - MP) * DM;
        f32x4 v[4]; float ss = 0.f;
#pragma unroll
        for (int j = 0; j < 4; ++j) { v[j] = *(const f32x4*)(h + (size_t)row * DM + j * 256 + lane * 4); ss += v[j][0] * v[j][0] + v[j][1] * v[j][1] + v[j][2] * v[j][2] + v[j][3] * v[j][3]; }
        const float r = rsqrtf(wave_sum(ss, lane) * (1.0f / DM) + EPSF);
#pragma unroll
        for (int j = 0; j < 4; ++j) { const f32x4 w = *(const f32x4*)(p.final_norm_w + j * 256 + lane * 4); *(f32x4*)(dst + j * 256 + lane * 4) = v[j] * r * w; }
    }
}

constexpr int LDS_STAGE = 160 * 1024 - 256;
constexpr int LDS_BYTES = LDS_STAGE + 16;
static_assert(MixLds::END * 4 <= LDS_STAGE && RetLds::END <= LDS_STAGE && SsdLds::END <= LDS_STAGE && 2 * 64 * LDP * 2 <= SsdLds::DT - SsdLds::PS && HgLds::END <= LDS_STAGE && GdLds::END <= LDS_STAGE && pg8::STAGE_BYTES <= LDS_STAGE && 65536 <= LDS_STAGE, "LDS carve");

__global__ void __launch_bounds__(512, 2) k_mega(Params p) {
    extern __shared__ __attribute__((aligned(16))) unsigned char smem[];
    LAS unsigned char* lds = (LAS unsigned char*)smem;
    const int blk = blockIdx.x, nblk = gridDim.x;
    volatile LAS unsigned* xbw = (volatile LAS unsigned*)(lds + LDS_STAGE);
    if (threadIdx.x < 4) xbw[threadIdx.x] = 0u;
    __syncthreads();
    XcdBarrier xb = xcd_barrier_post((unsigned*)(p.ws + WS_BAR), xbw);
#ifndef REP_PREP
#define REP_PREP 1
#endif
#ifndef REP_ROWNORM
#define REP_ROWNORM 1
#endif
#ifndef REP_GEMMIN
#define REP_GEMMIN 1
#endif
#ifndef REP_GDNPRE
#define REP_GDNPRE 1
#endif
#ifndef REP_MIXER
#define REP_MIXER 1
#endif
    for (int r = 0; r < REP_PREP; ++r) { ph_prep(p, lds, blk, nblk); if (r + 1 < REP_PREP) xcd_barrier(xb); }
    cooperative_groups::this_grid().sync();
    xcd_barrier(xb);
#pragma unroll 1
    for (int l = 0; l < DEPTH; ++l) {
        for (int r = 0; r < REP_ROWNORM; ++r) { ph_rownorm(p, l, blk, nblk); xcd_barrier(xb); }
        for (int r = 0; r < REP_GEMMIN; ++r) { ph_gemm_in(p, l, lds, blk, nblk); xcd_barrier(xb); }
#ifndef REP_A
#define REP_A 1
#define REP_B 1
#endif
        for (int r = 0; r < REP_A; ++r) { ph_pre(p, l, lds, blk, nblk); xcd_barrier(xb); }
        for (int r = 0; r < REP_B; ++r) { ph_seq(p, l, lds, blk, nblk); xcd_barrier(xb); }
        ph_post(p, l, blk, nblk); xcd_barrier(xb);
        ph_gemm_out(p, l, lds, blk, nblk);
        xcd_barrier(xb);
    }
    ph_final(p, blk, nblk);
}

extern "C" void kernel_launch(void* const* d_in, const int* in_sizes, int n_in, void* d_out, int out_size, void* d_ws, size_t ws_size, hipStream_t stream) {
    static int grid = 0;
    if (grid == 0) {
        if (n_in != 27 || (size_t)out_size != O_END || ws_size < WS_END) { fprintf(stderr, "kernel_launch: unexpected shapes: n_in %d out %d (want %zu) ws %zu (want %zu)\n", n_in, out_size, (size_t)O_END, ws_size, (size_t)WS_END); grid = -1; return; }
        if (hipFuncSetAttribute((const void*)k_mega, hipFuncAttributeMaxDynamicSharedMemorySize, LDS_BYTES) != hipSuccess) { fprintf(stderr, "kernel_launch: hipFuncSetAttribute failed\n"); grid = -1; return; }
        int dev = 0, cus = 0, per_cu = 0;
        if (hipGetDevice(&dev) != hipSuccess || hipDeviceGetAttribute(&cus, hipDeviceAttributeMultiprocessorCount, dev) != hipSuccess) { fprintf(stderr, "kernel_launch: device query failed\n"); grid = -1; return; }
        if (hipOccupancyMaxActiveBlocksPerMultiprocessor(&per_cu, (const void*)k_mega, 512, LDS_BYTES) != hipSuccess || per_cu < 1) { fprintf(stderr, "kernel_launch: occupancy query says %d blocks per CU\n", per_cu); grid = -1; return; }
        grid = cus;
    }
    if (grid < 0) return;
    Params p{};
    const float** pp = (const float**)&p;
    for (int i = 0; i < 27; ++i) pp[i] = (const float*)d_in[i];
    p.out = (float*)d_out; p.ws = (unsigned char*)d_ws;
    (void)hipMemsetAsync((unsigned char*)d_ws + WS_BAR, 0, 16384, stream);
    void* args[] = {&p};
    const hipError_t e = hipLaunchCooperativeKernel((const void*)k_mega, dim3(grid), dim3(512), args, LDS_BYTES, stream);
    if (e != hipSuccess) fprintf(stderr, "kernel_launch: cooperative launch failed: %s (grid %d)\n", hipGetErrorString(e), grid);
}
```

Baseline: 2.454 ms.

## Overlap global loads across barriers and stage scan outputs through LDS

Replaces __syncthreads in the chunk pre-processing units with an LDS-only barrier. This barrier waits only on lgkmcnt, so prefetches of the next unit's global data stay in flight across it. The sequential scan item is reworked into three wave roles: compute waves double-buffer per-chunk register loads, two waves stream state factors into LDS, and two store waves write output rows as packed bf16 vectors from an LDS staging buffer. Scattered scalar global stores are replaced by these coalesced writes. Lane reductions switch from ds_bpermute to DPP for widths up to 16. The changes add LDS usage and extra wave specialization, and introduce REP_* probe loops that default to one iteration.

```diff
diff --git a/kernel.hip b/kernel.hip
--- a/kernel.hip
+++ b/kernel.hip
@@ -66,14 +66,15 @@
 __device__ __forceinline__ float sigmoid_f(float x) { return 1.0f / (1.0f + __expf(-x)); }
 __device__ __forceinline__ float silu_f(float x) { return x / (1.0f + __expf(-x)); }
 __device__ __forceinline__ float softplus_f(float x) { return x > 20.0f ? x : log1pf(__expf(x)); }
+__device__ __forceinline__ void lds_barrier() { asm volatile("s_waitcnt lgkmcnt(0)" ::: "memory"); __builtin_amdgcn_s_barrier(); asm volatile("" ::: "memory"); }
 __device__ __forceinline__ int opaque_tid() { int t = threadIdx.x; asm volatile("" : "+v"(t)); return t; }
 __device__ __forceinline__ float lane_xor(float v, int k, int lane) { return __int_as_float(__builtin_amdgcn_ds_bpermute((lane ^ k) << 2, __float_as_int(v))); }
 __device__ __forceinline__ float lane_up(float v, int k, int lane) { return __int_as_float(__builtin_amdgcn_ds_bpermute(((lane - k) & 63) << 2, __float_as_int(v))); }
-__device__ __forceinline__ float wave_sum(float v, int lane) {
-#pragma unroll
-    for (int o = 32; o > 0; o >>= 1) v += lane_xor(v, o, lane);
-    return v;
-}
+template <int CTRL> __device__ __forceinline__ float dpp_mov(float v) { return __int_as_float(__builtin_amdgcn_update_dpp(0, __float_as_int(v), CTRL, 0xf, 0xf, true)); }
+__device__ __forceinline__ float sum4(float v) { v += dpp_mov<0xB1>(v); v += dpp_mov<0x4E>(v); return v; }
+__device__ __forceinline__ float sum8(float v) { v = sum4(v); v += dpp_mov<0x141>(v); return v; }
+__device__ __forceinline__ float sum16(float v) { v = sum8(v); v += dpp_mov<0x140>(v); return v; }
+__device__ __forceinline__ float wave_sum(float v, int lane) { v = sum16(v); v += lane_xor(v, 16, lane); v += lane_xor(v, 32, lane); return v; }
 
 
 #define XB_TMO      128
@@ -602,12 +603,12 @@
     const float lg2 = log2f(1.0f - exp2f(-5.0f - (float)hu));
     const int i0 = c == 0 ? 48 : 0, nlast = 64 - i0;
     unsigned char* rec = rec_ret(p, b, c, hu);
-    __syncthreads();
+    lds_barrier();
     RR.q.to_lds(RawT, tid);
 #pragma unroll
     for (int k = 0; k < 2; ++k) *(LAS u32x4*)(RotT + (tid + 512 * k) * 4) = RR.rt[k];
     if (v_next >= 0) RR.load(p, v_next, tid);
-    __syncthreads();
+    lds_barrier();
 #pragma unroll
     for (int n_ = 0; n_ < 4; ++n_) { const int e = tid + 512 * n_; const int i = e >> 5, d = e & 31; float qa, qb, ka, kb;
         { const LAS bf16_t* pr = RawT + i * 192; const float cs = RotT[i * 64 + 2 * d], sn = RotT[i * 64 + 2 * d + 1];
@@ -620,7 +621,7 @@
     for (int n_ = 0; n_ < 8; ++n_) { const int e = tid + 512 * n_; const int i = e >> 6, d = e & 63;
         float v = bf2f(RawT[i * 192 + 128 + d]); v = i >= i0 ? v : 0.f; const float vh = v * fexp2((float)(63 - i) * lg2);
         VT[d * LDP + i] = f2bf(v); VH[d * LDP + i] = f2bf(vh); }
-    __syncthreads();
+    lds_barrier();
 #pragma unroll
     for (int tt = 0; tt < 2; ++tt) { const int t = wid * 2 + tt, I = t >> 2, J = t & 3; f32x4 acc = (f32x4){0.f, 0.f, 0.f, 0.f};
         if (J <= I) {
@@ -630,7 +631,7 @@
 #pragma unroll
         for (int r = 0; r < 4; ++r) { const int j = 16 * J + 4 * fq + r; acc[r] = (j <= i && j >= i0) ? acc[r] * fexp2((float)(i - j) * lg2) : 0.f; }
         st_bf4(Ps + i * LDP + 16 * J + 4 * fq, acc); }
-    __syncthreads();
+    lds_barrier();
     { const int w = wid & 3; bf16x8 bb[2];
 #pragma unroll
         for (int s = 0; s < 2; ++s) bb[s] = frag_ld(wid < 4 ? VT : VH, LDP, 16 * w + fc, 32 * s + 8 * fq);
@@ -661,10 +662,10 @@
     const float lbv = ((const float*)(p.ws + WS_LB))[layer * 256 + hu * 64 + lane];
     const int i0 = c == 0 ? 48 : 0;
     unsigned char* rec = rec_hgrn(p, b, c, hu);
-    __syncthreads();
+    lds_barrier();
     RR.q.to_lds(RawT, tid);
     if (v_next >= 0) RR.load(p, v_next, tid);
-    __syncthreads();
+    lds_barrier();
     if (wid < 4) { float acc = 0.f; float afr[16];
 #pragma unroll
         for (int ii = 0; ii < 16; ++ii) { const int i = 16 * wid + ii; afr[ii] = bf2f(RawT[i * 192 + 64 + lane]); }
@@ -678,7 +679,7 @@
         for (int n_ = 0; n_ < 16; ++n_) { const int e = tid - 256 + 256 * n_; const int i = e >> 6, d = e & 63;
             const LAS bf16_t* pr = RawT + i * 192; float q = silu_f(bf2f(pr[d])) * 0.125f, v = bf2f(pr[128 + d]); if (i < i0) { q = 0.f; v = 0.f; }
             Qr[i * 64 + d] = q; VT[d * LDP + i] = f2bf(v); } }
-    __syncthreads();
+    lds_barrier();
 #pragma unroll 2
     for (int n_ = 0; n_ < 8; ++n_) { const int e = tid + 512 * n_; const int i = e >> 6, d = e & 63, I = i >> 4;
         const float T0 = Ls[15 * 64 + d], T1 = Ls[31 * 64 + d], T2 = Ls[47 * 64 + d], T3 = Ls[63 * 64 + d];
@@ -691,7 +692,7 @@
         if (I <= 1) { Bp = T0 + T1; Kt[(48 + i) * LDP + d] = f2bf(k * fexp2(Bp - Gi)); }
         if (I <= 2) { Bp = T0 + T1 + T2; Kt[(96 + i) * LDP + d] = f2bf(k * fexp2(Bp - Gi)); }
         if (i == 0) Av[d] = fexp2(Gl); }
-    __syncthreads();
+    lds_barrier();
 #pragma unroll
     for (int tt = 0; tt < 2; ++tt) { const int t = wid * 2 + tt, I = t >> 2, J = t & 3; f32x4 acc = (f32x4){0.f, 0.f, 0.f, 0.f};
         if (J <= I) { const int kb = (I == 0 ? 0 : I == 1 ? 16 : I == 2 ? 48 : 96) + 16 * J;
@@ -701,7 +702,7 @@
 #pragma unroll
         for (int r = 0; r < 4; ++r) { const int j = 16 * J + 4 * fq + r; acc[r] = (j <= i) ? acc[r] : 0.f; }
         st_bf4(Ps + i * LDP + 16 * J + 4 * fq, acc); }
-    __syncthreads();
+    lds_barrier();
     { const int w = wid & 3; bf16x8 bb[2];
 #pragma unroll
         for (int s = 0; s < 2; ++s) bb[s] = frag_ld(VT, LDP, 16 * w + fc, 32 * s + 8 * fq);
@@ -740,7 +741,7 @@
     const int i0 = c == 0 ? 48 : 0, t0 = 64 * c - 48;
     unsigned char* rec = rec_ssd(p, b, c, gg);
     const float psmv = RR.psmv;
-    __syncthreads();
+    lds_barrier();
     if (wid < 2) { const int hd = gg * 2 + wid;
         float dt = softplus_f(psmv + p.ssd_dt_bias[layer * 4 + hd]); dt = lane >= i0 ? dt : 0.f;
         float G = -dt * __expf(p.ssd_a_log[layer * 4 + hd]) * L2E;
@@ -750,7 +751,7 @@
 #pragma unroll
     for (int k = 0; k < 7; ++k) { const int id = tid + 512 * k; if (id < SSD_NPIECE) *(LAS u32x4*)(RawT + (id / 48) * 384 + (id % 48) * 8) = RR.raw[k]; }
     if (t_next >= 0) RR.load(p, t_next, tid);
-    __syncthreads();
+    lds_barrier();
 #pragma unroll 1
     for (int n = 0; n < 3; ++n) { const int e = tid + 512 * n, ch = e % 384, tr = e / 384, part = ch >> 7, j = ch & 127, chf = part * 256 + gg * 128 + j;
         const float w0 = cw[chf], w1 = cw[768 + chf], w2 = cw[2 * 768 + chf], w3 = cw[3 * 768 + chf], bias = cb[chf];
@@ -771,7 +772,7 @@
             else {
 #pragma unroll
                 for (int ii = 0; ii < 8; ++ii) Cs[(ib + ii) * LDP2 + j] = f2bf(a[ii]); } } }
-    __syncthreads();
+    lds_barrier();
 #pragma unroll
     for (int tt = 0; tt < 2; ++tt) { const int t = wid * 2 + tt, I = t >> 2, J = t & 3; f32x4 acc = (f32x4){0.f, 0.f, 0.f, 0.f};
         if (J <= I) {
@@ -783,7 +784,7 @@
 #pragma unroll
             for (int r = 0; r < 4; ++r) { const int j = 16 * J + 4 * fq + r; pv[r] = (j <= i && j >= i0) ? acc[r] * fexp2(gi - Gv[h2 * 64 + j]) : 0.f; }
             st_bf4(Ps + (h2 * 64 + i) * LDP + 16 * J + 4 * fq, pv); } }
-    __syncthreads();
+    lds_barrier();
     { bf16x8 bv[2], bh[2]; unsigned char* hrec = rec + SS_HEAD + (size_t)hh * 24576; const float dsk = p.ssd_d[layer * 4 + gg * 2 + hh];
 #pragma unroll
         for (int s = 0; s < 2; ++s) { bv[s] = frag_ld(VT, LDP, hh * 64 + 16 * ws + fc, 32 * s + 8 * fq); bh[s] = frag_ld(VH, LDP, hh * 64 + 16 * ws + fc, 32 * s + 8 * fq); }
@@ -824,10 +825,10 @@
     constexpr float L2E = 1.4426950408889634f;
     const int i0 = c == 0 ? 48 : 0;
     const float sva = RR.q.sv[0], svb = RR.q.sv[1];
-    __syncthreads();
+    lds_barrier();
     RR.q.to_lds(RawT, tid);
     if (v_next >= 0) RR.load(p, v_next, tid);
-    __syncthreads();
+    lds_barrier();
     if (wid == 0) {
         float g = -__expf(p.gdn_a_log[layer * 4 + hu]) * softplus_f(sva + p.gdn_dt_bias[layer * 4 + hu]) * L2E, be = sigmoid_f(svb); if (lane < i0) { g = 0.f; be = 0.f; }
 #pragma unroll
@@ -844,16 +845,16 @@
         for (int ii = 0; ii < 8; ++ii) { const int i = 8 * tr + ii;
             float a = silu_f(w0 * raw[ii] + w1 * raw[ii + 1] + w2 * raw[ii + 2] + w3 * raw[ii + 3]); if (i < i0) a = 0.f;
             dst[i * 64 + d] = a; } }
-    __syncthreads();
+    lds_barrier();
     { const int ri = tid >> 3, sg = tid & 7; float q[8], k[8], sq = 0.f, sk = 0.f;
 #pragma unroll
         for (int x = 0; x < 8; ++x) { q[x] = Qf[ri * 64 + sg * 8 + x]; k[x] = Kf[ri * 64 + sg * 8 + x]; sq += q[x] * q[x]; sk += k[x] * k[x]; }
-        sq += lane_xor(sq, 1, lane); sq += lane_xor(sq, 2, lane); sq += lane_xor(sq, 4, lane); sk += lane_xor(sk, 1, lane); sk += lane_xor(sk, 2, lane); sk += lane_xor(sk, 4, lane);
+        sq = sum8(sq); sk = sum8(sk);
         const float rq = rsqrtf(sq + EPSF) * 0.125f, rk = rsqrtf(sk + EPSF);
 #pragma unroll
         for (int x = 0; x < 8; ++x) { q[x] *= rq; k[x] *= rk; Kf[ri * 64 + sg * 8 + x] = k[x]; KnT[(sg * 8 + x) * LDP + ri] = f2bf(k[x]); }
         *(LAS u32x4*)(Qn + ri * LDP + sg * 8) = pack_bf8(q); *(LAS u32x4*)(Kn + ri * LDP + sg * 8) = pack_bf8(k); }
-    __syncthreads();
+    lds_barrier();
 #pragma unroll
     for (int tt = 0; tt < 2; ++tt) { const int t = wid * 2 + tt, I = t >> 2, J = t & 3; f32x4 a1 = (f32x4){0.f, 0.f, 0.f, 0.f}, a2 = (f32x4){0.f, 0.f, 0.f, 0.f};
         if (J <= I) {
@@ -864,14 +865,14 @@
         for (int r = 0; r < 4; ++r) { const int j = 16 * J + 4 * fq + r; const float dec = j <= i ? fexp2(gi - Gv[j]) : 0.f; const float mm = j < i ? a1[r] * dec * bi : 0.f; nm[r] = -mm; qk[r] = a2[r] * dec;
             if (J == I) MD[(I * 16 + fc) * 16 + 4 * fq + r] = mm; }
         st_bf4(NM + i * LDP + 16 * J + 4 * fq, nm); st_bf4(QK + i * LDP + 16 * J + 4 * fq, qk); }
-    __syncthreads();
+    lds_barrier();
     if (wid == 0) { const int I = fq, cc = fc; float x[16];
 #pragma unroll
         for (int i = 0; i < 16; ++i) { float acc = (i == cc) ? 1.0f : 0.0f;
 #pragma unroll
             for (int j = 0; j < i; ++j) acc -= MD[(I * 16 + i) * 16 + j] * x[j];
             x[i] = acc; TD[(I * 16 + i) * 16 + cc] = f2bf(acc); } }
-    __syncthreads();
+    lds_barrier();
     const int isW = wid >> 2, ws = wid & 3, colx = 16 * ws + fc;
     const LAS float* rhs = isW ? Kf : Vf;
     f32x4 X[4];
@@ -892,7 +893,7 @@
         for (int m = 0; m < 4; ++m)
 #pragma unroll
             for (int r = 0; r < 4; ++r) Wt[(16 * m + 4 * fq + r) * LDP + colx] = f2bf(-X[m][r]); }
-    __syncthreads();
+    lds_barrier();
     { const int tsel = wid >> 1; const LAS bf16_t* tile = tsel == 0 ? Wt : tsel == 1 ? Qn : tsel == 2 ? QK : KnT; unsigned char* dst = gd + (tsel == 0 ? GD_W : tsel == 1 ? GD_Q : tsel == 2 ? GD_P : GD_K);
 #pragma unroll
         for (int x = 0; x < 4; ++x) { const int sl = (wid & 1) * 4 + x, m = sl >> 1, s = sl & 1; bf16x8 f = frag_ld_perm(tile, LDP, 16 * m + fc, 32 * s, fq);
@@ -925,33 +926,43 @@
 template <int MIX>
 __device__ void seq_item(const Params& p, int layer, int b_in, int hd_in, LAS unsigned char* lds) {
     constexpr int DK = MIX == 2 ? 128 : 64, NT = DK / 16, NS = DK / 32;
-    constexpr int NFS = MIX == 2 ? 16 : MIX == 1 ? 32 : 8, FPW = NFS / 4;
+    constexpr int NFS = MIX == 2 ? 16 : MIX == 1 ? 32 : 8, FPW = NFS / 2;
     constexpr int YC = MIX == 0 ? 0 : MIX == 1 ? 256 : MIX == 2 ? 512 : 768;
     const int b = __builtin_amdgcn_readfirstlane(b_in), hd = __builtin_amdgcn_readfirstlane(hd_in);
     const int tid = opaque_tid(), wid = __builtin_amdgcn_readfirstlane(tid >> 6), lane = tid & 63, fq = lane >> 4, fc = lane & 15;
-    const int ws = wid & 3; const bool cw = wid < 4;
-    const int fs0 = (wid & 3) * FPW;
+    const int ws = wid & 3; const bool cw = wid < 4, lw = wid == 4 || wid == 5, sw = wid >= 6;
+    const int fs0 = (wid & 1) * FPW;
     LAS unsigned char* FS = lds;
-    bf16_t* yb = (bf16_t*)(p.ws + WS_Y) + (size_t)(b * TP) * DM + YC + hd * 64 + 16 * ws + fc;
+    LAS float* Os = (LAS float*)(lds + 65536);
+    bf16_t* yb = (bf16_t*)(p.ws + WS_Y) + (size_t)(b * TP) * DM + YC + hd * 64;
+    auto store_rows = [&](int c) {
+        const int i0 = c == 0 ? 48 : 0, t0 = 64 * c - 48, ri = (wid - 6) * 32 + (lane >> 1), hf = lane & 1; const LAS float* src = Os + (c & 1) * 64 * OSP + ri * OSP + hf * 32;
+        float o[32];
+#pragma unroll
+        for (int k4 = 0; k4 < 8; ++k4) { const f32x4 v = *(const LAS f32x4*)(src + 4 * k4); o[4 * k4] = v[0]; o[4 * k4 + 1] = v[1]; o[4 * k4 + 2] = v[2]; o[4 * k4 + 3] = v[3]; }
+        if (ri >= i0) { u32x4* dst = (u32x4*)(yb + (size_t)(t0 + ri) * DM + hf * 32);
+#pragma unroll
+            for (int k8 = 0; k8 < 4; ++k8) dst[k8] = pack_bf8(o + 8 * k8); } };
     auto fbase = [&](int c) -> const unsigned char* { return MIX == 2 ? rec_ssd(p, b, c, hd >> 1) + SS_QF : MIX == 1 ? rec_gdn(p, b, c, hd) + GD_W : (MIX == 0 ? rec_hgrn(p, b, c, hd) : rec_ret(p, b, c, hd)) + HR_QF; };
     f32x4 S[NT];
 #pragma unroll
     for (int m = 0; m < NT; ++m) S[m] = (f32x4){0.f, 0.f, 0.f, 0.f};
     const f32x4 zero4 = (f32x4){0.f, 0.f, 0.f, 0.f};
-    SeqRegs<MIX> R; bf16x8 fr[FPW];
-    if (cw) R.load(p, b, 0, hd, ws, lane, fq);
-    else { const unsigned char* f0 = fbase(0); const unsigned char* f1 = fbase(1);
+    SeqRegs<MIX> R0, R1; bf16x8 fr[FPW];
+    if (cw) { R0.load(p, b, 0, hd, ws, lane, fq); R1.load(p, b, 1, hd, ws, lane, fq); }
+    else if (lw) { const unsigned char* f0 = fbase(0); const unsigned char* f1 = fbase(1);
 #pragma unroll
         for (int x = 0; x < FPW; ++x) fr[x] = *(const bf16x8*)(f0 + ((size_t)(fs0 + x) * 64 + lane) * 16);
 #pragma unroll
         for (int x = 0; x < FPW; ++x) *(LAS bf16x8*)(FS + ((size_t)(fs0 + x) * 64 + lane) * 16) = fr[x];
 #pragma unroll
         for (int x = 0; x < FPW; ++x) fr[x] = *(const bf16x8*)(f1 + ((size_t)(fs0 + x) * 64 + lane) * 16); }
-    __syncthreads();
-    for (int c = 0; c < NCHUNK; ++c) {
-        const int i0 = c == 0 ? 48 : 0, t0 = 64 * c - 48, cn = min(c + 1, NCHUNK - 1);
-        const LAS unsigned char* Fc = FS + (size_t)((c & 1) * NFS) * 1024 + lane * 16;
-        if (cw) {
+    lds_barrier();
+    if (cw) {
+        auto step = [&](const int c, SeqRegs<MIX>& R) __attribute__((always_inline)) {
+            LAS float* Ob = Os + (c & 1) * 64 * OSP + 16 * ws + fc;
+            const LAS unsigned char* Fc = FS + (size_t)((c & 1) * NFS) * 1024 + lane * 16;
+
             bf16x8 Sb[NS];
 #pragma unroll
             for (int s = 0; s < NS; ++s) Sb[s] = pack_acc2(S[2 * s], S[2 * s + 1]);
@@ -968,7 +979,7 @@
 #pragma unroll
                     for (int s = 0; s < 2; ++s) { o = mfma16(*(const LAS bf16x8*)(Fc + (16 + mi * 2 + s) * 1024), ub[s], o); o = mfma16(*(const LAS bf16x8*)(Fc + (8 + mi * 2 + s) * 1024), Sb[s], o); }
 #pragma unroll
-                    for (int r = 0; r < 4; ++r) { const int i = 16 * mi + 4 * fq + r; if (i >= i0) yb[(size_t)(t0 + i) * DM] = f2bf(o[r]); } }
+                    for (int r = 0; r < 4; ++r) Ob[(16 * mi + 4 * fq + r) * OSP] = o[r]; }
                 const float al = R.al[0][0];
 #pragma unroll
                 for (int m = 0; m < 4; ++m) { S[m] = S[m] * al;
@@ -981,21 +992,27 @@
                     for (int s = 0; s < NS; ++s) o2 = mfma16(*(const LAS bf16x8*)(Fc + (mi * NS + s) * 1024), Sb[s], o2);
                     const f32x4 o1 = unpack_acc(R.oi[mi]);
 #pragma unroll
-                    for (int r = 0; r < 4; ++r) { const int i = 16 * mi + 4 * fq + r; if (i >= i0) yb[(size_t)(t0 + i) * DM] = f2bf(o1[r] + (MIX == 2 ? R.eg[MIX == 2 ? mi : 0][r] : 1.0f) * o2[r]); } }
+                    for (int r = 0; r < 4; ++r) Ob[(16 * mi + 4 * fq + r) * OSP] = o1[r] + (MIX == 2 ? R.eg[MIX == 2 ? mi : 0][r] : 1.0f) * o2[r]; }
 #pragma unroll
                 for (int m = 0; m < NT; ++m) { const f32x4 d = unpack_acc(R.ds[MIX == 1 ? 0 : m]);
 #pragma unroll
                     for (int r = 0; r < 4; ++r) S[m][r] = (MIX == 0 ? R.al[MIX == 0 ? (m & 3) : 0][r] : R.al[0][0]) * S[m][r] + d[r]; }
             }
-            R.load(p, b, cn, hd, ws, lane, fq);
-        } else {
+            R.load(p, b, min(c + 2, NCHUNK - 1), hd, ws, lane, fq);
+            lds_barrier();
+        };
+        for (int c = 0; c < NCHUNK; c += 2) { step(c, R0); if (c + 1 < NCHUNK) step(c + 1, R1); }
+    } else if (lw) {
+        for (int c = 0; c < NCHUNK; ++c) {
             const unsigned char* f2 = fbase(min(c + 2, NCHUNK - 1));
 #pragma unroll
             for (int x = 0; x < FPW; ++x) *(LAS bf16x8*)(FS + ((size_t)(((c + 1) & 1) * NFS + fs0 + x) * 64 + lane) * 16) = fr[x];
 #pragma unroll
             for (int x = 0; x < FPW; ++x) fr[x] = *(const bf16x8*)(f2 + ((size_t)(fs0 + x) * 64 + lane) * 16);
-        }
-        __syncthreads();
+            lds_barrier(); }
+    } else {
+        for (int c = 0; c < NCHUNK; ++c) { if (c > 0) store_rows(c - 1); lds_barrier(); }
+        store_rows(NCHUNK - 1);
     }
     if (cw) { float* so = p.out + (MIX == 0 ? O_HGRN_P : MIX == 1 ? O_GDN_P : MIX == 2 ? O_SSD_P : O_RET_P) + (((size_t)layer * NB + b) * 4 + hd) * (DK * 64);
 #pragma unroll
@@ -1024,7 +1041,7 @@
             float q = 0.f;
 #pragma unroll
             for (int k = 0; k < 8; ++k) { o[k] *= silu_f(z[k]); q += o[k] * o[k]; }
-            q += lane_xor(q, 1, lane); q += lane_xor(q, 2, lane); q += lane_xor(q, 4, lane); q += lane_xor(q, 8, lane);
+            q = sum16(q);
             const float rstd = rsqrtf(q * (1.0f / 128.0f) + EPSF);
 #pragma unroll
             for (int k = 0; k < 8; ++k) o[k] *= rstd * nw[k];
@@ -1033,17 +1050,17 @@
             float s = 0.f;
 #pragma unroll
             for (int k = 0; k < 8; ++k) s += o[k];
-            s += lane_xor(s, 1, lane); s += lane_xor(s, 2, lane); s += lane_xor(s, 4, lane); const float mu = s * (1.0f / 64.0f); float q = 0.f;
+            s = sum8(s); const float mu = s * (1.0f / 64.0f); float q = 0.f;
 #pragma unroll
             for (int k = 0; k < 8; ++k) { o[k] -= mu; q += o[k] * o[k]; }
-            q += lane_xor(q, 1, lane); q += lane_xor(q, 2, lane); q += lane_xor(q, 4, lane); const float rstd = rsqrtf(q * (1.0f / 64.0f) + EPSF);
+            q = sum8(q); const float rstd = rsqrtf(q * (1.0f / 64.0f) + EPSF);
 #pragma unroll
             for (int k = 0; k < 8; ++k) o[k] = (o[k] * rstd * nw[k] + nb[k]) * silu_f(z[k]);
         } else {
             float q = 0.f;
 #pragma unroll
             for (int k = 0; k < 8; ++k) q += o[k] * o[k];
-            q += lane_xor(q, 1, lane); q += lane_xor(q, 2, lane); q += lane_xor(q, 4, lane); const float rstd = rsqrtf(q * (1.0f / 64.0f) + EPSF);
+            q = sum8(q); const float rstd = rsqrtf(q * (1.0f / 64.0f) + EPSF);
 #pragma unroll
             for (int k = 0; k < 8; ++k) o[k] = o[k] * rstd * nw[k] * silu_f(z[k]);
         }
@@ -1071,8 +1088,16 @@
     LAS unsigned char* lds = lds_in; asm volatile("" : "+s"(lds));
     LAS float* L = (LAS float*)lds;
     if (blk < 128) { const int b = blk >> 4, k = blk & 15;
+#ifndef REP_SQ
+#define REP_SQ 1
+#endif
+        for (int rep = 0; rep < REP_SQ; ++rep)
         if (k < 4) seq_item<2>(p, layer, b, k, lds); else if (k < 8) seq_item<1>(p, layer, b, k - 4, lds); else if (k < 12) seq_item<0>(p, layer, b, k - 8, lds); else seq_item<3>(p, layer, b, k - 12, lds); }
     else for (int d = blk - 128; d < DECB * N_MU; d += nblk - 128) { const int s = NB + d / N_MU, mu = d % N_MU;
+#ifndef REP_DEC2
+#define REP_DEC2 1
+#endif
+        for (int rep = 0; rep < REP_DEC2; ++rep)
         if (mu < 4) mixer_item<0>(p, layer, s, mu, L); else if (mu < 8) mixer_item<1>(p, layer, s, mu - 4, L); else if (mu < 10) mixer_item<2>(p, layer, s, mu - 8, L); else mixer_item<3>(p, layer, s, mu - 10, L); }
 }
 
@@ -1095,7 +1120,7 @@
 
 constexpr int LDS_STAGE = 160 * 1024 - 256;
 constexpr int LDS_BYTES = LDS_STAGE + 16;
-static_assert(MixLds::END * 4 <= LDS_STAGE && RetLds::END <= LDS_STAGE && SsdLds::END <= LDS_STAGE && 2 * 64 * LDP * 2 <= SsdLds::DT - SsdLds::PS && HgLds::END <= LDS_STAGE && GdLds::END <= LDS_STAGE && pg8::STAGE_BYTES <= LDS_STAGE && 65536 <= LDS_STAGE, "LDS carve");
+static_assert(MixLds::END * 4 <= LDS_STAGE && RetLds::END <= LDS_STAGE && SsdLds::END <= LDS_STAGE && 2 * 64 * LDP * 2 <= SsdLds::DT - SsdLds::PS && HgLds::END <= LDS_STAGE && GdLds::END <= LDS_STAGE && pg8::STAGE_BYTES <= LDS_STAGE && 65536 + 2 * 64 * OSP * 4 <= LDS_STAGE, "LDS carve");
 
 __global__ void __launch_bounds__(512, 2) k_mega(Params p) {
     extern __shared__ __attribute__((aligned(16))) unsigned char smem[];
```

Measured after the change: 2.417 ms. Within noise of the previous version (-1.5%).
